# Kernel tuning notes

Measured on AMD Instinct MI355X. Metric: run time of the kernel, lower is better.

## Reference

```python
"""Hybrid decoder layer with parallel head groups (Hymba-style integration).

One layer (DEPTH = 1) over the residual stream x: (BATCH, SEQ, D_MODEL) float32.
  h   = RMSNorm(x)
  P   = h @ w_in            single combined input projection, columns partitioned into
        [NSA q | NSA k/v for compressed, selected, window branches | NSA branch gates | gMLP u,v]
  A   = native sparse attention head group (16 query heads, 4 KV groups, ALiBi, QK-norm)
  Bm  = chunked gMLP spatial-gating head group (8 channel groups, causal 128x128 mixing per group)
  x   = x + concat(A, Bm) @ w_out
  x   = x + ConvFFN(RMSNorm(x))   gated MLP with causal depthwise conv (width 3) before the activation
Output: (BATCH, SEQ, D_MODEL).
"""
import numpy as np
import jax
import jax.numpy as jnp
from jax import lax

D_MODEL = 2048
BATCH = 4
SEQ = 4096
DEPTH = 1

D_MIX = D_MODEL
NSA_HEADS = 16
NSA_KV_GROUPS = 4
NSA_REP = NSA_HEADS // NSA_KV_GROUPS
HEAD_DIM = 64
NSA_WIDTH = NSA_HEADS * HEAD_DIM
GMLP_WIDTH = D_MIX - NSA_WIDTH
GMLP_GROUPS = 8
GMLP_GROUP_DIM = GMLP_WIDTH // GMLP_GROUPS
GMLP_CHUNK = 128
CMP_BLOCK = 32
CMP_STRIDE = 16
CMP_HIDDEN = 256
SEL_BLOCK = 64
SEL_TOPK = 16
WINDOW = 512
Q_BLOCK = 128
N_BRANCH = 3
Q_COLS = NSA_WIDTH
KV_COLS = NSA_KV_GROUPS * HEAD_DIM
GATE_COLS = NSA_HEADS * N_BRANCH
IN_COLS = Q_COLS + 6 * KV_COLS + GATE_COLS + 2 * GMLP_WIDTH
D_FF = 5632
CONV_WIDTH = 3
NORM_EPS = 1e-6
LN_EPS = 1e-5
NEG_BIG = -1e30
SEL_BIG = 1e9


def _rms_norm(x, w):
    xf = x.astype(jnp.float32)
    y = xf * lax.rsqrt(jnp.mean(xf * xf, axis=-1, keepdims=True) + NORM_EPS)
    return (y * w.astype(jnp.float32)).astype(x.dtype)


def _layer_norm(x, w, b):
    xf = x.astype(jnp.float32)
    mu = jnp.mean(xf, axis=-1, keepdims=True)
    var = jnp.mean(jnp.square(xf - mu), axis=-1, keepdims=True)
    y = (xf - mu) * lax.rsqrt(var + LN_EPS)
    return (y * w.astype(jnp.float32) + b.astype(jnp.float32)).astype(x.dtype)


def _masked_softmax(s, mask):
    s = jnp.where(mask, s, NEG_BIG)
    m = jnp.max(s, axis=-1, keepdims=True)
    e = jnp.where(mask, jnp.exp(s - m), 0.0)
    return e / jnp.maximum(jnp.sum(e, axis=-1, keepdims=True), 1e-30)


def _alibi_slopes(n):
    return np.power(2.0, -8.0 * np.arange(1, n + 1) / n).astype(np.float32)


def _cmp_sel_overlap(n_cmp, n_sel):
    start = np.arange(n_cmp)[:, None] * CMP_STRIDE
    s0 = np.arange(n_sel)[None, :] * SEL_BLOCK
    return ((start < s0 + SEL_BLOCK) & (start + CMP_BLOCK > s0)).astype(np.float32)


def _compress(raw, idx, pos, w1, w2):
    blk = raw[:, idx] + pos[None, None, :, None, :]
    b, n, l, g, d = blk.shape
    blk = blk.transpose(0, 3, 1, 2, 4).reshape(b, g, n, l * d)
    return jax.nn.gelu(blk @ w1) @ w2


def _nsa(q, kc_raw, vc_raw, ks, vs, kw, vw, gate_logits, q_norm_w, k_norm_w, cmp_pos, cmp_w1, cmp_w2):
    B, T, _ = q.shape
    G, R, Dh = NSA_KV_GROUPS, NSA_REP, HEAD_DIM
    n_cmp = (T - CMP_BLOCK) // CMP_STRIDE + 1
    n_sel = T // SEL_BLOCK
    k_sel = min(SEL_TOPK, n_sel)
    n_qb = T // Q_BLOCK

    q = _rms_norm(q.reshape(B, T, NSA_HEADS, Dh), q_norm_w) * (Dh ** -0.5)
    q = q.reshape(B, T, G, R, Dh).transpose(0, 2, 3, 1, 4)
    gates = jax.nn.sigmoid(gate_logits.astype(jnp.float32))
    gates = gates.reshape(B, T, G, R, N_BRANCH).transpose(0, 2, 3, 1, 4)

    def kv_heads(a):
        return a.reshape(B, T, G, Dh)

    idx_c = np.arange(n_cmp)[:, None] * CMP_STRIDE + np.arange(CMP_BLOCK)[None, :]
    kc = _rms_norm(_compress(kv_heads(kc_raw), idx_c, cmp_pos[0], cmp_w1[0], cmp_w2[0]), k_norm_w[0])
    vc = _compress(kv_heads(vc_raw), idx_c, cmp_pos[1], cmp_w1[1], cmp_w2[1])
    cmp_end = jnp.asarray(idx_c[:, -1].astype(np.int32))
    cmp_center = jnp.asarray(idx_c.mean(axis=1).astype(np.float32))
    overlap = jnp.asarray(_cmp_sel_overlap(n_cmp, n_sel))

    ks = _rms_norm(kv_heads(ks), k_norm_w[1]).transpose(0, 2, 1, 3).reshape(B, G, n_sel, SEL_BLOCK, Dh)
    vs = kv_heads(vs).transpose(0, 2, 1, 3).reshape(B, G, n_sel, SEL_BLOCK, Dh)

    pad = ((0, 0), (0, 0), (WINDOW, 0), (0, 0))
    kw = jnp.pad(_rms_norm(kv_heads(kw), k_norm_w[2]).transpose(0, 2, 1, 3), pad)
    vw = jnp.pad(kv_heads(vw).transpose(0, 2, 1, 3), pad)

    slopes = jnp.asarray(_alibi_slopes(NSA_HEADS).reshape(G, R))[None, :, :, None, None]
    b_idx = jnp.arange(B)[:, None, None, None]
    g_idx = jnp.arange(G)[None, :, None, None]
    sel_off = jnp.arange(SEL_BLOCK, dtype=jnp.int32)
    win_off = jnp.arange(WINDOW + Q_BLOCK, dtype=jnp.int32)
    blk_ids = jnp.arange(n_sel, dtype=jnp.int32)

    def attend_block(qb):
        q0 = qb * Q_BLOCK
        qblk = lax.dynamic_slice_in_dim(q, q0, Q_BLOCK, axis=3)
        gblk = lax.dynamic_slice_in_dim(gates, q0, Q_BLOCK, axis=3)
        t = q0 + jnp.arange(Q_BLOCK, dtype=jnp.int32)
        tf = t.astype(jnp.float32)

        s_c = jnp.einsum('bgrqd,bgnd->bgrqn', qblk, kc).astype(jnp.float32)
        s_c = s_c - slopes * (tf[:, None] - cmp_center[None, :])
        p_c = _masked_softmax(s_c, cmp_end[None, :] <= t[:, None])
        o_c = jnp.einsum('bgrqn,bgnd->bgrqd', p_c.astype(vc.dtype), vc)

        imp = jnp.einsum('bgrqn,nj->bgqj', p_c, overlap)
        cur = t[:, None] // SEL_BLOCK
        valid = blk_ids[None, :] <= cur
        forced = (blk_ids[None, :] == 0) | (blk_ids[None, :] == cur) | (blk_ids[None, :] == cur - 1)
        score = jnp.where(valid, jnp.where(forced, SEL_BIG, imp), -SEL_BIG)
        top_val, top_idx = lax.top_k(score, k_sel)
        kg = ks[b_idx, g_idx, top_idx]
        vg = vs[b_idx, g_idx, top_idx]
        pos = top_idx[..., None] * SEL_BLOCK + sel_off
        m_s = (top_val > -0.5 * SEL_BIG)[..., None] & (pos <= t[:, None, None])
        s_s = jnp.einsum('bgrqd,bgqkld->bgrqkl', qblk, kg).astype(jnp.float32)
        s_s = s_s - slopes[..., None] * (tf[:, None, None] - pos.astype(jnp.float32))[:, :, None]
        n_keys = k_sel * SEL_BLOCK
        p_s = _masked_softmax(s_s.reshape(B, G, R, Q_BLOCK, n_keys),
                              m_s.reshape(B, G, 1, Q_BLOCK, n_keys)).reshape(s_s.shape)
        o_s = jnp.einsum('bgrqkl,bgqkld->bgrqd', p_s.astype(vg.dtype), vg)

        kwb = lax.dynamic_slice_in_dim(kw, q0, WINDOW + Q_BLOCK, axis=2)
        vwb = lax.dynamic_slice_in_dim(vw, q0, WINDOW + Q_BLOCK, axis=2)
        posw = q0 - WINDOW + win_off
        dist = t[:, None] - posw[None, :]
        m_w = (posw[None, :] >= 0) & (dist >= 0) & (dist < WINDOW)
        s_w = jnp.einsum('bgrqd,bgkd->bgrqk', qblk, kwb).astype(jnp.float32)
        s_w = s_w - slopes * dist.astype(jnp.float32)
        p_w = _masked_softmax(s_w, m_w)
        o_w = jnp.einsum('bgrqk,bgkd->bgrqd', p_w.astype(vwb.dtype), vwb)

        o = gblk[..., 0:1] * o_c + gblk[..., 1:2] * o_s + gblk[..., 2:3] * o_w
        return o.astype(q.dtype)

    out = lax.map(attend_block, jnp.arange(n_qb, dtype=jnp.int32))
    return out.transpose(1, 0, 4, 2, 3, 5).reshape(B, T, NSA_WIDTH)


def _spatial_gating(z, ln_w, ln_b, sw, sb):
    B, T, _ = z.shape
    u, v = jnp.split(jax.nn.gelu(z), 2, axis=-1)
    v = _layer_norm(v, ln_w, ln_b)
    v = v.reshape(B, T // GMLP_CHUNK, GMLP_CHUNK, GMLP_GROUPS, GMLP_GROUP_DIM)
    causal = jnp.tril(jnp.ones((GMLP_CHUNK, GMLP_CHUNK), dtype=bool))
    w = jnp.where(causal[None], sw, jnp.zeros_like(sw))
    v_mix = jnp.einsum('gts,bnsgc->bntgc', w, v) + sb.T[None, None, :, :, None]
    return u * v_mix.reshape(B, T, GMLP_WIDTH)


def _conv_ffn(x, w_up, conv_w, conv_b, w_down):
    h = x @ w_up
    T = h.shape[1]
    hp = jnp.pad(h, ((0, 0), (CONV_WIDTH - 1, 0), (0, 0)))
    h = conv_b + sum(conv_w[k] * hp[:, k:k + T] for k in range(CONV_WIDTH))
    gate, up = jnp.split(h, 2, axis=-1)
    return (jax.nn.silu(gate) * up) @ w_down


def setup_inputs(seed: int = 0) -> dict:
    key = jax.random.key(seed)
    ks = jax.random.split(key, 18)
    f32 = jnp.float32
    nrm = lambda k, shape, s: jax.random.normal(k, shape, f32) * s
    return {
        "x": nrm(ks[0], (BATCH, SEQ, D_MODEL), 1.0),
        "attn_norm_w": 1.0 + nrm(ks[1], (D_MODEL,), 0.02),
        "w_in": nrm(ks[2], (D_MODEL, IN_COLS), D_MODEL ** -0.5),
        "q_norm_w": 1.0 + nrm(ks[3], (HEAD_DIM,), 0.02),
        "k_norm_w": 1.0 + nrm(ks[4], (N_BRANCH, HEAD_DIM), 0.02),
        "cmp_pos": nrm(ks[5], (2, CMP_BLOCK, HEAD_DIM), 0.1),
        "cmp_w1": nrm(ks[6], (2, CMP_BLOCK * HEAD_DIM, CMP_HIDDEN), (CMP_BLOCK * HEAD_DIM) ** -0.5),
        "cmp_w2": nrm(ks[7], (2, CMP_HIDDEN, HEAD_DIM), CMP_HIDDEN ** -0.5),
        "gmlp_ln_w": 1.0 + nrm(ks[8], (GMLP_WIDTH,), 0.02),
        "gmlp_ln_b": nrm(ks[9], (GMLP_WIDTH,), 0.02),
        "spatial_w": nrm(ks[10], (GMLP_GROUPS, GMLP_CHUNK, GMLP_CHUNK), 0.5 * GMLP_CHUNK ** -0.5),
        "spatial_b": 1.0 + nrm(ks[11], (GMLP_GROUPS, GMLP_CHUNK), 0.1),
        "w_out": nrm(ks[12], (D_MIX, D_MODEL), D_MIX ** -0.5),
        "ffn_norm_w": 1.0 + nrm(ks[13], (D_MODEL,), 0.02),
        "w_up": nrm(ks[14], (D_MODEL, 2 * D_FF), D_MODEL ** -0.5),
        "conv_w": nrm(ks[15], (CONV_WIDTH, 2 * D_FF), CONV_WIDTH ** -0.5),
        "conv_b": nrm(ks[16], (2 * D_FF,), 0.02),
        "w_down": nrm(ks[17], (D_FF, D_MODEL), D_FF ** -0.5),
    }


def reference(x, attn_norm_w, w_in, q_norm_w, k_norm_w, cmp_pos, cmp_w1, cmp_w2, gmlp_ln_w, gmlp_ln_b,
              spatial_w, spatial_b, w_out, ffn_norm_w, w_up, conv_w, conv_b, w_down):
    splits = [int(c) for c in np.cumsum([Q_COLS] + [KV_COLS] * 6 + [GATE_COLS])]
    for _ in range(DEPTH):
        h = _rms_norm(x, attn_norm_w)
        proj = h @ w_in
        q, kc, vc, ksl, vsl, kwn, vwn, gl, z = jnp.split(proj, splits, axis=-1)
        a = _nsa(q, kc, vc, ksl, vsl, kwn, vwn, gl, q_norm_w, k_norm_w, cmp_pos, cmp_w1, cmp_w2)
        b = _spatial_gating(z, gmlp_ln_w, gmlp_ln_b, spatial_w, spatial_b)
        x = x + jnp.concatenate([a, b], axis=-1) @ w_out
        x = x + _conv_ffn(_rms_norm(x, ffn_norm_w), w_up, conv_w, conv_b, w_down)
    return x
```

## Files before the change

kernel.hip:

```cpp
#include <hip/hip_runtime.h>
#include <cstdio>
#include <cstdint>

constexpr int D_MODEL = 2048, BATCH = 4, SEQ = 4096, MTOK = BATCH * SEQ;
constexpr int IN_COLS = 4656, NPROJ = 4864;
constexpr int D_FF = 5632, N_UP = 2 * D_FF;
constexpr int NBG = 16;
constexpr size_t KVSZ = (size_t)NBG * SEQ * 64;
constexpr float LOG2E = 1.4426950408889634f;

constexpr size_t MiB = 1u << 20;
constexpr size_t WS_CTL = 0;
constexpr size_t WS_WIN = 1 * MiB, WS_WOUT = 20 * MiB, WS_WUP = 28 * MiB, WS_WDOWN = 72 * MiB, WS_W1C = 94 * MiB;
constexpr size_t WS_SMALL = 96 * MiB;
constexpr size_t SM_BIASP = 0, SM_BIAS1 = 65536, SM_R2 = 131072, SM_W2T = 196608  , SM_SWB = 262144  ;
constexpr size_t WS_XN = 97 * MiB;
constexpr size_t WS_Q = 161 * MiB;
constexpr size_t WS_KV6 = 193 * MiB;
constexpr size_t WS_U = 241 * MiB, WS_GV = 273 * MiB;
constexpr size_t WS_GATES = 305 * MiB;
constexpr size_t WS_VSTAT = 308 * MiB;
constexpr size_t WS_KC = 310 * MiB, WS_VC = 310 * MiB + 524288;
constexpr size_t WS_HC = 311 * MiB;
constexpr size_t WS_AB = 315 * MiB;
constexpr size_t WS_SSQ = 379 * MiB;
constexpr size_t WS_G = 161 * MiB;
constexpr size_t WS_HID = 381 * MiB;
constexpr size_t WS_HLAST = 381 * MiB, WS_FIRST = 388 * MiB;
constexpr size_t WS_END = 469 * MiB;

#define LAS __attribute__((address_space(3)))
typedef unsigned short bf16_t;
typedef unsigned u32x4_t __attribute__((ext_vector_type(4)));
typedef unsigned u32x2_t __attribute__((ext_vector_type(2)));
typedef float f32x4_t __attribute__((ext_vector_type(4)));

__device__ __forceinline__ float bf2f(unsigned short h) { return __uint_as_float(((unsigned)h) << 16); }
__device__ __forceinline__ unsigned f2bf(float f) { unsigned u = __float_as_uint(f); return (u + 0x7fffu + ((u >> 16) & 1u)) >> 16; }
__device__ __forceinline__ unsigned pk2(float lo, float hi) { return f2bf(lo) | (f2bf(hi) << 16); }
__device__ __forceinline__ float gelu_tanh(float x) {
    const float u = 0.7978845608028654f * (x + 0.044715f * x * x * x);
    const float e = __builtin_amdgcn_exp2f(-2.8853900817779268f * u);
    return x * __builtin_amdgcn_rcpf(1.0f + e);
}
__device__ __forceinline__ float sigmoidf_(float x) { return __builtin_amdgcn_rcpf(1.0f + __builtin_amdgcn_exp2f(-LOG2E * x)); }
__device__ __forceinline__ float wave_sum(float v) {
#pragma unroll
    for (int o = 1; o < 64; o <<= 1) v += __shfl_xor(v, o);
    return v;
}
__device__ __forceinline__ void unpack8(u32x4_t r, float (&f)[8]) {
    f[0] = __uint_as_float(r.x << 16); f[1] = __uint_as_float(r.x & 0xffff0000u);
    f[2] = __uint_as_float(r.y << 16); f[3] = __uint_as_float(r.y & 0xffff0000u);
    f[4] = __uint_as_float(r.z << 16); f[5] = __uint_as_float(r.z & 0xffff0000u);
    f[6] = __uint_as_float(r.w << 16); f[7] = __uint_as_float(r.w & 0xffff0000u);
}

__device__ __forceinline__ int fresh_lane() { unsigned z_ = 0u; asm volatile("" : "+v"(z_)); return (int)__builtin_amdgcn_mbcnt_hi(~0u, __builtin_amdgcn_mbcnt_lo(~0u, z_)); }
__device__ __forceinline__ int fresh_tid(int wave_s) { return wave_s * 64 + fresh_lane(); }
namespace pg8 {
#define PG8_LAS __attribute__((address_space(3)))
typedef unsigned short bf16_t;
typedef short bf16x8 __attribute__((ext_vector_type(8)));
typedef float f32x4 __attribute__((ext_vector_type(4)));
typedef unsigned u32x4 __attribute__((ext_vector_type(4)));
constexpr int BM = 256, BK = 64, HALF = 128, HTB = HALF * BK * 2  , STAGE_BYTES = 8 * HTB, NXCD = 8, WGM = 8;

__host__ __device__ __forceinline__ int lds_byte(int r, int c) { const int st = (r >> 4) * 2 + (c >> 5), rr = r & 15, cc = c & 31, ob = rr * 64 + cc * 2; return st * 1024 + (ob ^ (((ob >> 9) & 1) << 5)); }
__host__ __device__ __forceinline__ void stage_rc(int b, int& R, int& C) { const int st = b / 1024, sb = b % 1024, swz = sb ^ (((sb >> 9) & 1) << 5); R = (st >> 1) * 16 + swz / 64; C = (st & 1) * 32 + (swz % 64) / 2; }
__host__ __device__ __forceinline__ int perm32(int rho) { const int n = rho >> 4, i = rho & 15; return 8 * (i >> 2) + 4 * n + (i & 3); }

struct Unit { int pm, pn; };
struct Gemm { const bf16_t* A; const bf16_t* Bt; int M, N, K, lda; };

struct StaticOrder {
    int nM, nN, nwg, G, c;
    __host__ __device__ void init(int M, int N, int G_, int c_) { nM = M / BM; nN = N / BM; nwg = nM * nN; G = G_; c = c_; }
    __host__ __device__ bool next(int i, Unit& u) const {
        const long L = (long)i * G + c; if (L >= nwg) return false;
        int wgid = (int)L; { const int q = nwg / NXCD, r = nwg % NXCD, xcd = wgid % NXCD, off = wgid / NXCD; wgid = (xcd < r ? xcd * (q + 1) : r * (q + 1) + (xcd - r) * q) + off; }
        const int nig = WGM * nN, gid = wgid / nig, fm = gid * WGM, gsz = (nM - fm) < WGM ? (nM - fm) : WGM;
        u.pm = fm + ((wgid % nig) % gsz); u.pn = (wgid % nig) / gsz; return true;
    }
    __device__ __forceinline__ void a_ready(const Unit&) const {}
    __device__ __forceinline__ void done(const Unit&) const {}
};

__device__ __forceinline__ unsigned cvt_pk_bf16(float lo, float hi) { unsigned r; asm volatile("v_cvt_pk_bf16_f32 %0, %1, %2" : "=v"(r) : "v"(lo), "v"(hi)); return r; }

struct EpiProj {
    static constexpr bool PERM = true, AFTER_DRAIN = false;
    bf16_t* Q; bf16_t* KV6; bf16_t* U; bf16_t* GV; float* GATES; float* VSTAT; const float* q_norm_w; const float* k_norm_w;
    __device__ __forceinline__ void operator()(const f32x4 (&acc)[2][2][4][2], const Unit& u, int wr, int wc, int fr, int fq) const {
        const int pn = u.pn, row0 = u.pm * BM + wr * 64 + fr;
        if (pn < 10) {
            const bool normed = (pn < 4) || pn == 6 || pn == 8;
            const float* w = pn < 4 ? q_norm_w : (k_norm_w + (pn == 6 ? 64 : 128));
            const float sc = pn < 4 ? 0.125f * LOG2E : 1.0f;
            f32x4 wv[2][2];
#pragma unroll
            for (int bj = 0; bj < 2; ++bj)
#pragma unroll
                for (int n = 0; n < 2; ++n) wv[bj][n] = normed ? (*(const f32x4*)(w + 32 * bj + 8 * fq + 4 * n)) * sc : (f32x4){1.f, 1.f, 1.f, 1.f};
#pragma unroll
            for (int ai = 0; ai < 2; ++ai)
#pragma unroll
                for (int m = 0; m < 4; ++m) {
                    const int row = row0 + ai * HALF + m * 16;
                    float r = 1.f;
                    if (normed) {
                        float ss = 0.f;
#pragma unroll
                        for (int bj = 0; bj < 2; ++bj)
#pragma unroll
                            for (int n = 0; n < 2; ++n) { const f32x4 x = acc[ai][bj][m][n]; ss += (x[0] * x[0] + x[1] * x[1]) + (x[2] * x[2] + x[3] * x[3]); }
                        ss += __shfl_xor(ss, 16); ss += __shfl_xor(ss, 32);
                        r = __builtin_amdgcn_rsqf(ss * (1.0f / 64.0f) + 1e-6f);
                    }
                    bf16_t* dst;
                    if (pn < 4) dst = Q + (size_t)row * 1024 + pn * 256 + wc * 64 + 8 * fq;
                    else { const int b = row >> 12, t = row & 4095; dst = KV6 + (size_t)(pn - 4) * KVSZ + ((size_t)((b * 4 + wc) * 4096 + t)) * 64 + 8 * fq; }
#pragma unroll
                    for (int bj = 0; bj < 2; ++bj) {
                        const f32x4 v0 = acc[ai][bj][m][0] * r * wv[bj][0], v1 = acc[ai][bj][m][1] * r * wv[bj][1];
                        u32x4 o; o.x = cvt_pk_bf16(v0[0], v0[1]); o.y = cvt_pk_bf16(v0[2], v0[3]); o.z = cvt_pk_bf16(v1[0], v1[1]); o.w = cvt_pk_bf16(v1[2], v1[3]);
                        *(u32x4*)(dst + 32 * bj) = o;
                    }
                }
        } else if (pn < 18) {
            const bool isv = pn >= 14; const int ct = isv ? pn - 14 : pn - 10;
            bf16_t* base = (isv ? GV : U) + ct * 256 + wc * 64 + 8 * fq;
#pragma unroll
            for (int ai = 0; ai < 2; ++ai)
#pragma unroll
                for (int m = 0; m < 4; ++m) {
                    const int row = row0 + ai * HALF + m * 16; float s1 = 0.f, s2 = 0.f;
#pragma unroll
                    for (int bj = 0; bj < 2; ++bj) {
                        f32x4 v0 = acc[ai][bj][m][0], v1 = acc[ai][bj][m][1];
#pragma unroll
                        for (int e = 0; e < 4; ++e) { v0[e] = gelu_tanh(v0[e]); v1[e] = gelu_tanh(v1[e]); s1 += v0[e] + v1[e]; s2 += v0[e] * v0[e] + v1[e] * v1[e]; }
                        u32x4 o; o.x = cvt_pk_bf16(v0[0], v0[1]); o.y = cvt_pk_bf16(v0[2], v0[3]); o.z = cvt_pk_bf16(v1[0], v1[1]); o.w = cvt_pk_bf16(v1[2], v1[3]);
                        *(u32x4*)(base + (size_t)row * 1024 + 32 * bj) = o;
                    }
                    if (isv) {
                        s1 += __shfl_xor(s1, 16); s1 += __shfl_xor(s1, 32); s2 += __shfl_xor(s2, 16); s2 += __shfl_xor(s2, 32);
                        if (fq == 0) { float* p = VSTAT + ((size_t)row * 16 + ct * 4 + wc) * 2; p[0] = s1; p[1] = s2; }
                    }
                }
        } else {
            if (wc == 0) {
#pragma unroll
                for (int ai = 0; ai < 2; ++ai)
#pragma unroll
                    for (int m = 0; m < 4; ++m) {
                        const int row = row0 + ai * HALF + m * 16;
#pragma unroll
                        for (int bj = 0; bj < 2; ++bj)
#pragma unroll
                            for (int n = 0; n < 2; ++n) {
                                const int L = 32 * bj + 8 * fq + 4 * n;
                                if (L < 48) { f32x4 v = acc[ai][bj][m][n]; f32x4 o; o[0] = sigmoidf_(v[0]); o[1] = sigmoidf_(v[1]); o[2] = sigmoidf_(v[2]); o[3] = sigmoidf_(v[3]); *(f32x4*)(GATES + (size_t)row * 48 + L) = o; }
                            }
                    }
            }
        }
    }
};
struct EpiRes1 {
    static constexpr bool PERM = false, AFTER_DRAIN = false;
    const float* x; float* out; bf16_t* X1b; float* SSQ;
    __device__ __forceinline__ void operator()(const f32x4 (&acc)[2][2][4][2], const Unit& u, int wr, int wc, int fr, int fq) const {
        const int row0 = u.pm * BM + wr * 64 + fr, col0 = u.pn * BM + wc * 32 + 4 * fq;
#pragma unroll
        for (int ai = 0; ai < 2; ++ai)
#pragma unroll
            for (int m = 0; m < 4; ++m) { const int row = row0 + ai * HALF + m * 16; const size_t off = (size_t)row * D_MODEL + col0; float ss = 0.f;
#pragma unroll
                for (int bj = 0; bj < 2; ++bj)
#pragma unroll
                    for (int n = 0; n < 2; ++n) { const size_t o2 = off + bj * HALF + n * 16; const f32x4 v = *(const f32x4*)(x + o2) + acc[ai][bj][m][n];
                        ss += (v[0] * v[0] + v[1] * v[1]) + (v[2] * v[2] + v[3] * v[3]);
                        u32x2_t w; w.x = cvt_pk_bf16(v[0], v[1]); w.y = cvt_pk_bf16(v[2], v[3]); *(u32x2_t*)(X1b + o2) = w; }
                ss += __shfl_xor(ss, 16); ss += __shfl_xor(ss, 32);
                if (fq == 0) SSQ[(size_t)row * 32 + u.pn * 4 + wc] = ss; }
    }
};
struct EpiDown {
    static constexpr bool PERM = false, AFTER_DRAIN = false;
    float* out; const bf16_t* X1b;
    __device__ __forceinline__ void operator()(const f32x4 (&acc)[2][2][4][2], const Unit& u, int wr, int wc, int fr, int fq) const {
        const int row0 = u.pm * BM + wr * 64 + fr, col0 = u.pn * BM + wc * 32 + 4 * fq;
#pragma unroll
        for (int ai = 0; ai < 2; ++ai)
#pragma unroll
            for (int m = 0; m < 4; ++m) { const size_t off = (size_t)(row0 + ai * HALF + m * 16) * D_MODEL + col0;
#pragma unroll
                for (int bj = 0; bj < 2; ++bj)
#pragma unroll
                    for (int n = 0; n < 2; ++n) { const u32x2_t w = *(const u32x2_t*)(X1b + off + bj * HALF + n * 16);
                        f32x4 v; v[0] = __uint_as_float(w.x << 16); v[1] = __uint_as_float(w.x & 0xffff0000u); v[2] = __uint_as_float(w.y << 16); v[3] = __uint_as_float(w.y & 0xffff0000u);
                        *(f32x4*)(out + off + bj * HALF + n * 16) = v + acc[ai][bj][m][n]; } }
    }
};
__device__ __forceinline__ unsigned f2bf_(float f) { unsigned u = __float_as_uint(f); return (u + 0x7fffu + ((u >> 16) & 1u)) >> 16; }
struct EpiUpConv {
    static constexpr bool PERM = true, AFTER_DRAIN = false;
    bf16_t* G; const float* SSQ; const float* cw; const float* cb; float* HLAST; float* FIRST; PG8_LAS unsigned char* xlds;
    __device__ __forceinline__ void operator()(const f32x4 (&acc)[2][2][4][2], const Unit& u, int wr, int wc, int fr_in, int fq_in) const {
        (void)fr_in; (void)fq_in;
        unsigned z_ = 0u; asm volatile("" : "+v"(z_));
        const int lane_ = (int)__builtin_amdgcn_mbcnt_hi(~0u, __builtin_amdgcn_mbcnt_lo(~0u, z_)); const int fr = lane_ & 15, fq = lane_ >> 4;
        const int row0 = u.pm * BM + wr * 64 + fr;
        PG8_LAS float* X = (PG8_LAS float*)xlds;
        const unsigned tile = (unsigned)(u.pm * (N_UP / 256) + u.pn);
        PG8_LAS float* R2L = X + 3072;
        { const int t_ = (wr * 4 + wc) * 64 + fq * 16 + fr;
          if (t_ < 256) { const f32x4* sp = (const f32x4*)(SSQ + (size_t)(u.pm * BM + t_) * 32); f32x4 a = sp[0];
#pragma unroll
              for (int i = 1; i < 8; ++i) a += sp[i];
              R2L[t_] = __builtin_amdgcn_rsqf(((a[0] + a[1]) + (a[2] + a[3])) * (1.0f / D_MODEL) + 1e-6f); } }
        asm volatile("s_waitcnt vmcnt(0) lgkmcnt(0)" ::: "memory"); __builtin_amdgcn_s_barrier(); asm volatile("" ::: "memory");
        const int lrow0 = wr * 64 + fr;
        if (fr >= 14) {
#pragma unroll
            for (int ai = 0; ai < 2; ++ai) { const int sg = 2 * ai + wr; const float r3 = R2L[lrow0 + ai * HALF + 48];
#pragma unroll
                for (int bj = 0; bj < 2; ++bj)
#pragma unroll
                    for (int n = 0; n < 2; ++n) { const f32x4 h = acc[ai][bj][3][n] * r3;
                        *(PG8_LAS f32x4*)(X + ((sg * 4 + wc) * 2 + (fr - 14)) * 64 + bj * 32 + 8 * fq + 4 * n) = h;
                        if (ai == 1 && wr == 1) *(f32x4*)(HLAST + (unsigned)((tile * 2 + (fr - 14)) * 256 + bj * HALF + wc * 32 + 8 * fq + 4 * n)) = h; } }
        }
        PG8_LAS float* Wl = X + 2048;
        { const int t_ = (wr * 4 + wc) * 64 + fq * 16 + fr;
#pragma unroll
          for (int i2 = 0; i2 < 2; ++i2) { const int i = t_ + 512 * i2, k = i >> 8, p = i & 255, c = (p < 128 ? 0 : D_FF - 128) + u.pn * 128 + p;
              Wl[i] = k < 3 ? cw[(unsigned)(k * N_UP + c)] : cb[(unsigned)c]; } }
        asm volatile("s_waitcnt vmcnt(0) lgkmcnt(0)" ::: "memory"); __builtin_amdgcn_s_barrier(); asm volatile("" ::: "memory");
        const int cbase = u.pn * 128 + wc * 32 + 8 * fq;
        const bool seq_start = (u.pm & 15) == 0;
#pragma unroll
        for (int ai = 0; ai < 2; ++ai) {
            const int sg = 2 * ai + wr;
            float rs[4];
#pragma unroll
            for (int m = 0; m < 4; ++m) rs[m] = R2L[lrow0 + ai * HALF + m * 16];
            const bool defer = (ai == 0) && (wr == 0) && !seq_start && (fr < 2);
#pragma unroll
            for (int n = 0; n < 2; ++n) {
                unsigned pk[4][2];
#pragma unroll
                for (int e = 0; e < 4; ++e) {
                    asm volatile("" ::: "memory"); __builtin_amdgcn_sched_barrier(0);
                    PG8_LAS const float* wp = Wl + wc * 32 + 8 * fq + 4 * n + e;
                    const float wg0 = wp[0], wg1 = wp[256], wg2 = wp[512], bg = wp[768], wu0 = wp[128], wu1 = wp[384], wu2 = wp[640], bu = wp[896];
                    float hg1 = 0.f, hg2 = 0.f, hu1 = 0.f, hu2 = 0.f;
                    if (ai == 1 || wr == 1) { PG8_LAS const float* xp = X + (((sg - 1) * 4 + wc) * 2) * 64 + 8 * fq + 4 * n + e; hg2 = xp[0]; hg1 = xp[64]; hu2 = xp[32]; hu1 = xp[96]; }
                    float ag = hg1, bgp = fr == 0 ? hg2 : hg1, au = hu1, bup = fr == 0 ? hu2 : hu1;
#pragma unroll
                    for (int m = 0; m < 4; ++m) {
                        const float vg = acc[ai][0][m][n][e] * rs[m], vu = acc[ai][1][m][n][e] * rs[m];
                        const float rg1 = __uint_as_float(__builtin_amdgcn_update_dpp(0u, __float_as_uint(vg), 0x121, 0xf, 0xf, false)), rg2 = __uint_as_float(__builtin_amdgcn_update_dpp(0u, __float_as_uint(vg), 0x122, 0xf, 0xf, false));
                        const float ru1 = __uint_as_float(__builtin_amdgcn_update_dpp(0u, __float_as_uint(vu), 0x121, 0xf, 0xf, false)), ru2 = __uint_as_float(__builtin_amdgcn_update_dpp(0u, __float_as_uint(vu), 0x122, 0xf, 0xf, false));
                        const float pg1 = fr >= 1 ? rg1 : ag, pg2 = fr >= 2 ? rg2 : bgp, pu1 = fr >= 1 ? ru1 : au, pu2 = fr >= 2 ? ru2 : bup;
                        const float cg = bg + wg0 * pg2 + wg1 * pg1 + wg2 * vg, cu = bu + wu0 * pu2 + wu1 * pu1 + wu2 * vu;
                        if (m == 0 && defer) { float* fp = FIRST + (unsigned)((tile * 2 + fr) * 256 + wc * 32 + 8 * fq + 4 * n + e); fp[0] = cg; fp[HALF] = cu; }
                        const unsigned hb = f2bf_(cg * sigmoidf_(cg) * cu);
                        if ((e & 1) == 0) pk[m][e >> 1] = hb; else pk[m][e >> 1] |= hb << 16;
                        ag = rg1; bgp = rg2; au = ru1; bup = ru2;
                    }
                }
#pragma unroll
                for (int m = 0; m < 4; ++m)
                    if (!(m == 0 && defer)) { u32x2_t o; o.x = pk[m][0]; o.y = pk[m][1]; *(u32x2_t*)(G + (unsigned)((row0 + ai * HALF + m * 16) * D_FF + cbase + 4 * n)) = o; }
            }
        }
    }
};
template <class Epi, class Sched, bool ALIGN_EPI = false, bool SP2 = false>
__device__ __forceinline__ void gemm_phase(PG8_LAS unsigned char* lds, const Gemm g, const Sched& S, const Epi& E, const int wave_s) {
    const int tid = fresh_tid(wave_s), wid = wave_s, lane = tid & 63,
          wr = wid >> 2, wc = wid & 3, fr = lane & 15, fq = lane >> 4;
    const int K = g.K, nt = K / BK;
    unsigned voffA[2], voffB[2];
#pragma unroll
    for (int i = 0; i < 2; ++i) { int R, C; stage_rc(tid * 16 + i * 8192, R, C); const int Rb = Epi::PERM ? ((R & ~31) + perm32(R & 31)) : R;
        voffA[i] = (unsigned)(R * g.lda + C) * 2u; voffB[i] = (unsigned)(Rb * K + C) * 2u; }
    const size_t kstep = (size_t)(BK * 2);
    const size_t hstepA = (size_t)HALF * g.lda * 2, hstepB = (size_t)HALF * K * 2;
    const size_t tstepA = 2 * hstepA, tstepB = 2 * hstepB;
    const unsigned ldsw = (unsigned)wid * 1024u;
    const int aoff = lds_byte(wr * 64 + fr, fq * 8), boff = lds_byte(wc * 32 + fr, fq * 8);
#define PG8_SA(b, h) (((b) * 2 + (h)) * HTB)
#define PG8_SB(b, h) ((4 + (b) * 2 + (h)) * HTB)
#define PG8_STAGE(bufoff, gbase, voff) do { _Pragma("unroll") for (int _i = 0; _i < 2; ++_i) \
        __builtin_amdgcn_global_load_lds((const unsigned*)((const char*)(gbase) + (voff)[_i]), (PG8_LAS unsigned*)(lds + (bufoff) + ldsw + _i * 8192), 16, 0, 0); } while (0)
#define PG8_LDA(dst, b, h) do { _Pragma("unroll") for (int m = 0; m < 4; ++m) _Pragma("unroll") for (int k = 0; k < 2; ++k) dst[m][k] = *(const PG8_LAS bf16x8*)(lds + PG8_SA(b, h) + aoff + m * 2048 + k * 1024); } while (0)
#define PG8_LDB(dst, b, h) do { _Pragma("unroll") for (int n = 0; n < 2; ++n) _Pragma("unroll") for (int k = 0; k < 2; ++k) dst[n][k] = *(const PG8_LAS bf16x8*)(lds + PG8_SB(b, h) + boff + n * 2048 + k * 1024); } while (0)
#define PG8_MMA(ai, bj, At, Bt) do { __builtin_amdgcn_s_setprio(1); _Pragma("unroll") for (int m = 0; m < 4; ++m) _Pragma("unroll") for (int n = 0; n < 2; ++n) _Pragma("unroll") for (int k = 0; k < 2; ++k) \
        acc[ai][bj][m][n] = __builtin_amdgcn_mfma_f32_16x16x32_bf16(Bt[n][k], At[m][k], acc[ai][bj][m][n], 0, 0, 0); __builtin_amdgcn_s_setprio(0); } while (0)
#define PG8_WAIT_V(n) asm volatile("s_waitcnt vmcnt(" #n ")" ::: "memory")
#define PG8_WAIT_L(n) asm volatile("s_waitcnt lgkmcnt(" #n ")" ::: "memory")
#define PG8_BAR __builtin_amdgcn_s_barrier()
#define PG8_SCHED __builtin_amdgcn_sched_barrier(0)
    Unit cur, nxt; int ui = 0;
    if (!S.next(0, cur)) return;
    f32x4 acc[2][2][4][2];
#pragma unroll
    for (int a = 0; a < 2; ++a)
#pragma unroll
        for (int b = 0; b < 2; ++b)
#pragma unroll
            for (int m = 0; m < 4; ++m)
#pragma unroll
                for (int n = 0; n < 2; ++n) acc[a][b][m][n] = (f32x4){0.f, 0.f, 0.f, 0.f};
    bf16x8 At[4][2], B0[2][2], B1[2][2];
    const char* cA = (const char*)g.A + (size_t)cur.pm * tstepA; const char* cB = (const char*)g.Bt + (size_t)cur.pn * tstepB;
    S.a_ready(cur);
    if constexpr (SP2) {
        PG8_STAGE(PG8_SB(0, 0), cB, voffB); PG8_STAGE(PG8_SB(0, 1), cB + hstepB, voffB); PG8_STAGE(PG8_SA(0, 0), cA, voffA); PG8_STAGE(PG8_SA(0, 1), cA + hstepA, voffA);
        if (wr == 1) PG8_BAR;
        PG8_WAIT_V(2); PG8_BAR;
        PG8_STAGE(PG8_SB(1, 0), cB + kstep, voffB); PG8_STAGE(PG8_SA(1, 0), cA + kstep, voffA); PG8_STAGE(PG8_SB(1, 1), cB + hstepB + kstep, voffB);
        PG8_WAIT_V(6); PG8_BAR;
    } else {
        PG8_STAGE(PG8_SB(0, 0), cB, voffB); PG8_STAGE(PG8_SA(0, 0), cA, voffA); PG8_STAGE(PG8_SB(0, 1), cB + hstepB, voffB); PG8_STAGE(PG8_SA(0, 1), cA + hstepA, voffA);
        if (wr == 1) PG8_BAR;
        PG8_WAIT_V(4); PG8_BAR;
        PG8_STAGE(PG8_SB(1, 0), cB + kstep, voffB); PG8_STAGE(PG8_SA(1, 0), cA + kstep, voffA); PG8_STAGE(PG8_SB(1, 1), cB + hstepB + kstep, voffB);
        PG8_WAIT_V(6); PG8_BAR;
    }
    for (;;) {
        const bool has_next = S.next(ui + 1, nxt);
        const char* nA = has_next ? (const char*)g.A + (size_t)nxt.pm * tstepA : cA; const char* nB = has_next ? (const char*)g.Bt + (size_t)nxt.pn * tstepB : cB;
        for (int t = 0; t < nt; t += 2) {
            const bool last = (t == nt - 2);
            const char* a1 = cA + (size_t)(t + 1) * kstep;
            const char* a2 = last ? nA : cA + (size_t)(t + 2) * kstep; const char* b2 = last ? nB : cB + (size_t)(t + 2) * kstep;
            const char* a3 = a2 + kstep; const char* b3 = b2 + kstep;
            if (last && has_next) S.a_ready(nxt);
            if constexpr (SP2) {
            PG8_LDB(B0, 0, 0); PG8_LDB(B1, 0, 1); PG8_SCHED; PG8_LDA(At, 0, 0); PG8_STAGE(PG8_SA(1, 1), a1 + hstepA, voffA);
            PG8_WAIT_V(8); PG8_WAIT_L(0); PG8_BAR; PG8_MMA(0, 0, At, B0); PG8_MMA(0, 1, At, B1); PG8_BAR; PG8_SCHED;
            PG8_LDA(At, 0, 1); PG8_STAGE(PG8_SB(0, 0), b2, voffB); PG8_STAGE(PG8_SB(0, 1), b2 + hstepB, voffB); PG8_STAGE(PG8_SA(0, 0), a2, voffA);
            PG8_WAIT_V(8); PG8_WAIT_L(0); PG8_BAR; PG8_MMA(1, 0, At, B0); PG8_MMA(1, 1, At, B1); PG8_BAR; PG8_SCHED;
            PG8_LDB(B0, 1, 0); PG8_LDB(B1, 1, 1); PG8_SCHED; PG8_LDA(At, 1, 0); PG8_STAGE(PG8_SA(0, 1), a2 + hstepA, voffA);
            PG8_WAIT_V(8); PG8_WAIT_L(0); PG8_BAR; PG8_MMA(0, 0, At, B0); PG8_MMA(0, 1, At, B1); PG8_BAR; PG8_SCHED;
            PG8_LDA(At, 1, 1); PG8_STAGE(PG8_SB(1, 0), b3, voffB); PG8_STAGE(PG8_SB(1, 1), b3 + hstepB, voffB); PG8_STAGE(PG8_SA(1, 0), a3, voffA);
            PG8_WAIT_V(8); PG8_WAIT_L(0); PG8_BAR; PG8_MMA(1, 0, At, B0); PG8_MMA(1, 1, At, B1); PG8_BAR; PG8_SCHED;
            } else {
            PG8_LDB(B0, 0, 0); PG8_SCHED; PG8_LDA(At, 0, 0); PG8_STAGE(PG8_SA(1, 1), a1 + hstepA, voffA);
            PG8_WAIT_L(8); PG8_BAR; PG8_WAIT_L(0); PG8_MMA(0, 0, At, B0); PG8_BAR; PG8_SCHED;
            PG8_LDB(B1, 0, 1); PG8_STAGE(PG8_SB(0, 0), b2, voffB);
            PG8_BAR; PG8_WAIT_L(0); PG8_MMA(0, 1, At, B1); PG8_BAR;
            PG8_LDA(At, 0, 1); PG8_STAGE(PG8_SA(0, 0), a2, voffA);
            PG8_BAR; PG8_WAIT_L(0); PG8_MMA(1, 0, At, B0); PG8_BAR; PG8_SCHED;
            PG8_STAGE(PG8_SB(0, 1), b2 + hstepB, voffB);
            PG8_WAIT_V(6); PG8_BAR; PG8_MMA(1, 1, At, B1); PG8_BAR;
            PG8_LDB(B0, 1, 0); PG8_SCHED; PG8_LDA(At, 1, 0); PG8_STAGE(PG8_SA(0, 1), a2 + hstepA, voffA);
            PG8_WAIT_L(8); PG8_BAR; PG8_WAIT_L(0); PG8_MMA(0, 0, At, B0); PG8_BAR; PG8_SCHED;
            PG8_LDB(B1, 1, 1); PG8_STAGE(PG8_SB(1, 0), b3, voffB);
            PG8_BAR; PG8_WAIT_L(0); PG8_MMA(0, 1, At, B1); PG8_BAR;
            PG8_LDA(At, 1, 1); PG8_STAGE(PG8_SA(1, 0), a3, voffA);
            PG8_BAR; PG8_WAIT_L(0); PG8_MMA(1, 0, At, B0); PG8_BAR; PG8_SCHED;
            PG8_STAGE(PG8_SB(1, 1), b3 + hstepB, voffB);
            PG8_WAIT_V(6); PG8_BAR; PG8_MMA(1, 1, At, B1); PG8_BAR;
            }
        }
        if constexpr (ALIGN_EPI) { if (wr == 0) PG8_BAR; }
        if constexpr (!Epi::AFTER_DRAIN) { E(acc, cur, wr, wc, fr, fq); S.done(cur); }
        if (!has_next) break;
#pragma unroll
        for (int a = 0; a < 2; ++a)
#pragma unroll
            for (int b = 0; b < 2; ++b)
#pragma unroll
                for (int m = 0; m < 4; ++m)
#pragma unroll
                    for (int n = 0; n < 2; ++n) acc[a][b][m][n] = (f32x4){0.f, 0.f, 0.f, 0.f};
        cur = nxt; cA = nA; cB = nB; ++ui;
        if constexpr (ALIGN_EPI) { if (wr == 1) PG8_BAR; }
    }
    PG8_WAIT_V(0);
    if constexpr (!ALIGN_EPI) { if (wr == 0) PG8_BAR; }
    PG8_BAR;
    if constexpr (Epi::AFTER_DRAIN) { E.fused(acc, cur, wr, wc, fr, fq, lds, wid, lane); S.done(cur); }
#undef PG8_SA
#undef PG8_SB
#undef PG8_STAGE
#undef PG8_LDA
#undef PG8_LDB
#undef PG8_MMA
#undef PG8_WAIT_V
#undef PG8_WAIT_L
#undef PG8_BAR
#undef PG8_SCHED
}
}
constexpr int NWAVES = 8;
template <class RowMap>
__device__ __forceinline__ void transpose_item(const float* __restrict__ W, int K, int N, bf16_t* WT, const float* __restrict__ kscale, RowMap rm, LAS float* scr, int item, int lane) {
    const int nblk = (N + 31) / 32, kb = item / nblk, nb = item % nblk, k0 = 64 * kb, n0 = 32 * nb;
    const int nr = n0 + (lane & 31);
    float v[32];
#pragma unroll
    for (int i = 0; i < 32; ++i) { const int kk = 2 * i + (lane >> 5); v[i] = (nr < N) ? W[(size_t)(k0 + kk) * N + nr] : 0.f; }
    if (kscale) {
#pragma unroll
        for (int i = 0; i < 32; ++i) v[i] *= kscale[k0 + 2 * i + (lane >> 5)];
    }
#pragma unroll
    for (int i = 0; i < 32; ++i) scr[(2 * i + (lane >> 5)) * 33 + (lane & 31)] = v[i];
    asm volatile("s_waitcnt lgkmcnt(0)" ::: "memory");
    const int c = lane & 7;
#pragma unroll
    for (int j = 0; j < 4; ++j) { const int nl = (lane >> 3) + 8 * j, n = n0 + nl;
        if (n < N) { const LAS float* s = scr + (8 * c) * 33 + nl;
            u32x4_t o; o.x = pk2(s[0 * 33], s[1 * 33]); o.y = pk2(s[2 * 33], s[3 * 33]); o.z = pk2(s[4 * 33], s[5 * 33]); o.w = pk2(s[6 * 33], s[7 * 33]);
            *(u32x4_t*)(WT + (size_t)rm(n) * K + k0 + 8 * c) = o; } }
    asm volatile("s_waitcnt lgkmcnt(0)" ::: "memory");
}
struct RmIdent { __device__ __forceinline__ int operator()(int n) const { return n; } };
struct RmWin {
    __device__ __forceinline__ int operator()(int c) const {
        const int nc = c < 2560 ? c : (c < 2608 ? 4608 + (c - 2560) : 2560 + (c - 2608));
        const int tile = nc >> 8, L = nc & 255, wc = L >> 6, bj = (L >> 5) & 1, j = L & 31;
        return tile * 256 + 128 * bj + 32 * wc + j;
    }
};
struct RmWup {
    __device__ __forceinline__ int operator()(int c) const { const int up = c >= D_FF, cc = up ? c - D_FF : c; return (cc >> 7) * 256 + up * 128 + (cc & 127); }
};

struct Ptrs {
    const float* in[18]; float* out; unsigned char* ws;
};

__device__ __forceinline__ void p0_prologue(const Ptrs& P, LAS unsigned char* lds, int vcu, int G, const int wave) {
    const int lane = fresh_lane();
    LAS float* scr = (LAS float*)(lds + wave * 16384);
    const int gw = vcu * NWAVES + wave, NGW = G * NWAVES;
    unsigned char* ws = P.ws;
    bf16_t* WinT = (bf16_t*)(ws + WS_WIN); bf16_t* WoutT = (bf16_t*)(ws + WS_WOUT); bf16_t* WupT = (bf16_t*)(ws + WS_WUP); bf16_t* WdownT = (bf16_t*)(ws + WS_WDOWN); bf16_t* W1cT = (bf16_t*)(ws + WS_W1C);
    const float* x = P.in[0]; const float* attn_norm_w = P.in[1]; const float* w_in = P.in[2]; const float* cmp_pos = P.in[5]; const float* cmp_w1 = P.in[6];
    const float* w_out = P.in[12]; const float* ffn_norm_w = P.in[13]; const float* w_up = P.in[14]; const float* w_down = P.in[17];
    constexpr int I_IN = 32 * 146, I_UP = 32 * 352, I_W1 = 32 * 8, I_W2 = 4 * 2;
    constexpr int NITEMS = I_IN + I_UP + 2 * I_W1 + 2 * I_W2;
    (void)w_out; (void)w_down; (void)WoutT; (void)WdownT;
    for (int it = gw; it < NITEMS; it += NGW) {
        int r = it;
        if (r < I_IN) { transpose_item(w_in, 2048, IN_COLS, WinT, nullptr, RmWin(), scr, r, lane); continue; } r -= I_IN;
        if (r < I_UP) { transpose_item(w_up, 2048, N_UP, WupT, ffn_norm_w, RmWup(), scr, r, lane); continue; } r -= I_UP;
        if (r < I_W1) { transpose_item(cmp_w1, 2048, 256, W1cT, nullptr, RmIdent(), scr, r, lane); continue; } r -= I_W1;
        if (r < I_W1) { transpose_item(cmp_w1 + (size_t)2048 * 256, 2048, 256, W1cT + (size_t)256 * 2048, nullptr, RmIdent(), scr, r, lane); continue; } r -= I_W1;
        { const int kv = r >= I_W2 ? 1 : 0; transpose_item(P.in[7] + (size_t)kv * 256 * 64, 256, 64, (bf16_t*)(ws + WS_SMALL + SM_W2T) + (size_t)kv * 64 * 256, nullptr, RmIdent(), scr, r - kv * I_W2, lane); }
    }
    for (int i = gw * 64 + lane; i < 8 * 16384; i += NGW * 64) { const int t = (i >> 7) & 127, sx = i & 127; ((bf16_t*)(ws + WS_SMALL + SM_SWB))[i] = (bf16_t)(sx <= t ? f2bf(P.in[10][i]) : 0u); }
    for (int p = gw; p < 256; p += NGW) {
        const int L = 64 * ((p >> 5) & 3) + 32 * (p >> 7) + (p & 31);
        if (L >= 48) { u32x4_t z = {0u, 0u, 0u, 0u}; u32x4_t* d = (u32x4_t*)(WinT + (size_t)(18 * 256 + p) * 2048);
#pragma unroll
            for (int j = 0; j < 4; ++j) d[lane + 64 * j] = z; }
    }
    bf16_t* XN = (bf16_t*)(ws + WS_XN);
    for (int m = gw; m < MTOK; m += 2 * NGW) {
        const int m2 = m + NGW;
        const f32x4_t* xr = (const f32x4_t*)(x + (size_t)m * D_MODEL) + lane;
        const f32x4_t* xr2 = (const f32x4_t*)(x + (size_t)(m2 < MTOK ? m2 : m) * D_MODEL) + lane;
        f32x4_t v[8], v2[8]; float s = 0.f, s2 = 0.f;
#pragma unroll
        for (int j = 0; j < 8; ++j) { v[j] = xr[64 * j]; v2[j] = xr2[64 * j]; }
#pragma unroll
        for (int j = 0; j < 8; ++j) { s += (v[j][0] * v[j][0] + v[j][1] * v[j][1]) + (v[j][2] * v[j][2] + v[j][3] * v[j][3]); s2 += (v2[j][0] * v2[j][0] + v2[j][1] * v2[j][1]) + (v2[j][2] * v2[j][2] + v2[j][3] * v2[j][3]); }
        const float r = __builtin_amdgcn_rsqf(wave_sum(s) * (1.0f / D_MODEL) + 1e-6f), r2 = __builtin_amdgcn_rsqf(wave_sum(s2) * (1.0f / D_MODEL) + 1e-6f);
        u32x2_t* o8 = (u32x2_t*)(XN + (size_t)m * D_MODEL) + lane; u32x2_t* o82 = (u32x2_t*)(XN + (size_t)m2 * D_MODEL) + lane;
#pragma unroll
        for (int j = 0; j < 8; ++j) { const f32x4_t w = ((const f32x4_t*)attn_norm_w)[lane + 64 * j];
            u32x2_t o; o.x = pk2(v[j][0] * r * w[0], v[j][1] * r * w[1]); o.y = pk2(v[j][2] * r * w[2], v[j][3] * r * w[3]); o8[64 * j] = o;
            if (m2 < MTOK) { u32x2_t q; q.x = pk2(v2[j][0] * r2 * w[0], v2[j][1] * r2 * w[1]); q.y = pk2(v2[j][2] * r2 * w[2], v2[j][3] * r2 * w[3]); o82[64 * j] = q; } }
    }
    float* BIASP = (float*)(ws + WS_SMALL + SM_BIASP);
    for (int it = gw; it < 64; it += NGW) {
        const int kv = it >> 5, kc = it & 31; f32x4_t a = {0.f, 0.f, 0.f, 0.f};
        const float* pp = cmp_pos + kv * 2048 + kc * 64; const float* w1 = cmp_w1 + ((size_t)kv * 2048 + kc * 64) * 256;
        for (int k = 0; k < 64; ++k) { const f32x4_t w = ((const f32x4_t*)(w1 + (size_t)k * 256))[lane]; a += w * pp[k]; }
        ((f32x4_t*)(BIASP + (size_t)it * 256))[lane] = a;
    }
}

__device__ __forceinline__ void p1_tail_transposes(const Ptrs& P, LAS unsigned char* lds, int vb, int nb, const int wave) {
    const int lane = fresh_lane();
    LAS float* scr = (LAS float*)(lds + wave * 16384);
    const int gw = vb * NWAVES + wave, NGW = nb * NWAVES;
    unsigned char* ws = P.ws;
    constexpr int I_OUT = 32 * 64, I_DOWN = 88 * 64;
    for (int it = gw; it < I_OUT + I_DOWN; it += NGW) {
        if (it < I_OUT) transpose_item(P.in[12], 2048, 2048, (bf16_t*)(ws + WS_WOUT), nullptr, RmIdent(), scr, it, lane);
        else transpose_item(P.in[17], D_FF, 2048, (bf16_t*)(ws + WS_WDOWN), nullptr, RmIdent(), scr, it - I_OUT, lane);
    }
}

__device__ __forceinline__ void bias1_stage(unsigned char* ws, int idx  ) {
    const float* BIASP = (const float*)(ws + WS_SMALL + SM_BIASP); float* BIAS1 = (float*)(ws + WS_SMALL + SM_BIAS1);
    const int kv = idx >> 8, j = idx & 255; float s = 0.f;
    for (int kc = 0; kc < 32; ++kc) s += BIASP[(size_t)(kv * 32 + kc) * 256 + j];
    BIAS1[idx] = s;
}
namespace nsa {
using bf16x8 = __attribute__((ext_vector_type(8))) short;
using s16x4 = __attribute__((ext_vector_type(4))) short;
using f32x16 = __attribute__((ext_vector_type(16))) float;
typedef float f32x2_t __attribute__((ext_vector_type(2))); typedef __bf16 bf16x2_t __attribute__((ext_vector_type(2)));
constexpr int L_K = 0, L_V = 16384, L_WSF = 32768, L_OST = 34816, L_IMP = 100352, L_MASK = 116736, L_WU = 117248, L_END = 117312;
constexpr int SLOTB = 8192;
constexpr float THR = 8.0f;
#define NSA_SBAR() __builtin_amdgcn_sched_barrier(0)
__device__ __forceinline__ int crow(int r, int hi) { return (r & 3) + 8 * (r >> 2) + 4 * hi; }
__device__ __forceinline__ void glds16(const void* gbase  , unsigned voff  , unsigned lds_dst) { unsigned keep;
    asm volatile("s_mov_b32 %0, m0\n\ts_mov_b32 m0, %3\n\ts_nop 0\n\tglobal_load_lds_dwordx4 %1, %2\n\ts_mov_b32 m0, %0" : "=&s"(keep) : "v"(voff), "s"(gbase), "s"(lds_dst) : "memory"); }
__device__ __forceinline__ unsigned cvtpk_s(float lo, float hi) { f32x2_t v = {lo, hi}; bf16x2_t b = __builtin_convertvector(v, bf16x2_t); return __builtin_bit_cast(unsigned, b); }
#define NSA_WAIT_BAR() asm volatile("s_waitcnt vmcnt(0) lgkmcnt(0)\n\ts_barrier" ::: "memory")

__device__ __forceinline__ void qkt(f32x16& p0, f32x16& p1, LAS const char* Kslot, const bf16x8 (&qr)[4], int r32, int hi) {
    LAS const char* kb = Kslot + hi * 1024 + r32 * 16;
#pragma unroll
    for (int d0 = 0; d0 < 4; ++d0) {
        const bf16x8 b0 = *(LAS const bf16x8*)(kb + d0 * 2048);
        const bf16x8 b1 = *(LAS const bf16x8*)(kb + d0 * 2048 + 512);
        p0 = __builtin_amdgcn_mfma_f32_32x32x16_bf16(b0, qr[d0], p0, 0, 0, 0); p1 = __builtin_amdgcn_mfma_f32_32x32x16_bf16(b1, qr[d0], p1, 0, 0, 0);
    }
}
struct VFrag { s16x4 lo[2][4], hi[2][4]; };
__device__ __forceinline__ void vload(VFrag& f, int vb) {
#pragma unroll
    for (int d0 = 0; d0 < 2; ++d0)
#pragma unroll
        for (int ks = 0; ks < 4; ++ks) {
            asm volatile("ds_read_b64_tr_b16 %0,%1 offset:%c2" : "=&v"(f.lo[d0][ks]) : "v"(vb), "i"(d0 * 4096 + ks * 1024) : "memory");
            asm volatile("ds_read_b64_tr_b16 %0,%1 offset:%c2" : "=&v"(f.hi[d0][ks]) : "v"(vb), "i"(d0 * 4096 + ks * 1024 + 512) : "memory"); }
}
__device__ __forceinline__ void pvmma(f32x16 (&o)[2], VFrag& f, bf16x8 pa0, bf16x8 pa1, bf16x8 pa2, bf16x8 pa3) {
    asm volatile("s_waitcnt lgkmcnt(0)" : "+v"(f.lo[0][0]), "+v"(f.lo[0][1]), "+v"(f.lo[0][2]), "+v"(f.lo[0][3]), "+v"(f.hi[0][0]), "+v"(f.hi[0][1]), "+v"(f.hi[0][2]), "+v"(f.hi[0][3]) :: "memory");
    asm volatile("" : "+v"(f.lo[1][0]), "+v"(f.lo[1][1]), "+v"(f.lo[1][2]), "+v"(f.lo[1][3]), "+v"(f.hi[1][0]), "+v"(f.hi[1][1]), "+v"(f.hi[1][2]), "+v"(f.hi[1][3]));
    NSA_SBAR();
#pragma unroll
    for (int d0 = 0; d0 < 2; ++d0) {
#define NSA_PK(k) (bf16x8){f.lo[d0][k][0], f.lo[d0][k][1], f.lo[d0][k][2], f.lo[d0][k][3], f.hi[d0][k][0], f.hi[d0][k][1], f.hi[d0][k][2], f.hi[d0][k][3]}
        o[d0] = __builtin_amdgcn_mfma_f32_32x32x16_bf16(pa0, NSA_PK(0), o[d0], 0, 0, 0);
        o[d0] = __builtin_amdgcn_mfma_f32_32x32x16_bf16(pa1, NSA_PK(1), o[d0], 0, 0, 0);
        o[d0] = __builtin_amdgcn_mfma_f32_32x32x16_bf16(pa2, NSA_PK(2), o[d0], 0, 0, 0);
        o[d0] = __builtin_amdgcn_mfma_f32_32x32x16_bf16(pa3, NSA_PK(3), o[d0], 0, 0, 0);
#undef NSA_PK
    }
}
__device__ __forceinline__ void pv(f32x16 (&o)[2], int vb, bf16x8 pa0, bf16x8 pa1, bf16x8 pa2, bf16x8 pa3) { VFrag f; vload(f, vb); pvmma(o, f, pa0, pa1, pa2, pa3); }
__device__ __forceinline__ float rowmax32(const f32x16& p0, const f32x16& p1) {
    float a = __builtin_fmaxf(p0[0], p1[0]);
#pragma unroll
    for (int r = 1; r < 16; ++r) a = __builtin_fmaxf(a, __builtin_fmaxf(p0[r], p1[r]));
    auto rr = __builtin_amdgcn_permlane32_swap(__float_as_uint(a), __float_as_uint(a), false, false);
    return __builtin_fmaxf(__uint_as_float(rr[0]), __uint_as_float(rr[1]));
}
struct State { float m, l; f32x16 o[2]; };
__device__ __forceinline__ void state_init(State& s) { s.m = -1e30f; s.l = 0.f; s.o[0] = f32x16{}; s.o[1] = f32x16{}; }

template <int BMUL, int MASK, bool LOADV>
__device__ __forceinline__ void tile_scores(f32x16& p0, f32x16& p1, LAS const char* Kslot, const bf16x8 (&qr)[4], const f32x16& bk, float c0, float b32, int lim, int r32, int hi, VFrag& vf, int vb) {
#pragma unroll
    for (int r = 0; r < 16; ++r) { const float b = (BMUL == 1) ? bk[r] + c0 : __builtin_fmaf(bk[r], (float)BMUL, c0); p0[r] = b; p1[r] = b + b32; }
    qkt(p0, p1, Kslot, qr, r32, hi);
    if (LOADV) vload(vf, vb);
    const int limh = lim - 4 * hi;
#pragma unroll
    for (int r = 0; r < 16; ++r) {
        const int kk = (r & 3) + 8 * (r >> 2);
        if (MASK == 1) { if (!(kk <= limh)) p0[r] = -INFINITY; if (!(kk + 32 <= limh)) p1[r] = -INFINITY; }
        if (MASK == 2) { if (!(kk > limh)) p0[r] = -INFINITY; if (!(kk + 32 > limh)) p1[r] = -INFINITY; }
        if (MASK == 3) { if (!(kk < limh)) p0[r] = -INFINITY; if (!(kk + 32 < limh)) p1[r] = -INFINITY; }
    }
}
__device__ __forceinline__ float tile_ref(const State& st, float rb0, bool rowlive) { return (st.m < -1e29f && rowlive) ? rb0 : st.m; }
__device__ __forceinline__ void tile_softmax_pv(State& st, f32x16& p0, f32x16& p1, float mref, VFrag& vf, LAS float* wsf, int r32, int hi) {
    float a0 = p0[0], a1 = p1[0];
#pragma unroll
    for (int r = 1; r < 16; ++r) { a0 = __builtin_fmaxf(a0, p0[r]); a1 = __builtin_fmaxf(a1, p1[r]); }
    float mx = __builtin_fmaxf(a0, a1);
    { auto rr = __builtin_amdgcn_permlane32_swap(__float_as_uint(mx), __float_as_uint(mx), false, false); mx = __builtin_fmaxf(__uint_as_float(rr[0]), __uint_as_float(rr[1])); }
    if (__any(mx > THR)) {
        const float dl = __builtin_fmaxf(mx, 0.f), alpha = __builtin_amdgcn_exp2f(-dl);
        mref += dl; st.l *= alpha;
        if (hi == 0) wsf[r32] = alpha;
        asm volatile("s_waitcnt lgkmcnt(0)" ::: "memory");
#pragma unroll
        for (int r = 0; r < 16; ++r) { const float a = wsf[crow(r, hi)]; st.o[0][r] *= a; st.o[1][r] *= a; p0[r] -= dl; p1[r] -= dl; }
    }
    st.m = mref;
    float ls = 0.f;
#pragma unroll
    for (int r = 0; r < 16; ++r) { p0[r] = __builtin_amdgcn_exp2f(p0[r]); p1[r] = __builtin_amdgcn_exp2f(p1[r]); ls += p0[r] + p1[r]; }
    st.l += ls;
    u32x4_t pw0, pw1, pw2, pw3;
    pw0 = (u32x4_t){cvtpk_s(p0[0], p0[1]), cvtpk_s(p0[2], p0[3]), cvtpk_s(p0[4], p0[5]), cvtpk_s(p0[6], p0[7])};
    pw1 = (u32x4_t){cvtpk_s(p0[8], p0[9]), cvtpk_s(p0[10], p0[11]), cvtpk_s(p0[12], p0[13]), cvtpk_s(p0[14], p0[15])};
    pw2 = (u32x4_t){cvtpk_s(p1[0], p1[1]), cvtpk_s(p1[2], p1[3]), cvtpk_s(p1[4], p1[5]), cvtpk_s(p1[6], p1[7])};
    pw3 = (u32x4_t){cvtpk_s(p1[8], p1[9]), cvtpk_s(p1[10], p1[11]), cvtpk_s(p1[12], p1[13]), cvtpk_s(p1[14], p1[15])};
    pvmma(st.o, vf, __builtin_bit_cast(bf16x8, pw0), __builtin_bit_cast(bf16x8, pw1), __builtin_bit_cast(bf16x8, pw2), __builtin_bit_cast(bf16x8, pw3));
}
template <bool FIRST>
__device__ __forceinline__ void fold_branch(LAS float* ostg, State& st, float gate, LAS float* wsf, int r32, int hi) {
    float l = st.l;
    { auto rr = __builtin_amdgcn_permlane32_swap(__float_as_uint(l), __float_as_uint(l), false, false); l = __uint_as_float(rr[0]) + __uint_as_float(rr[1]); }
    const float f = l > 0.f ? gate / l : 0.f;
    asm volatile("s_waitcnt lgkmcnt(0)" ::: "memory");
    if (hi == 0) wsf[r32] = f;
    asm volatile("s_waitcnt lgkmcnt(0)" ::: "memory");
#pragma unroll
    for (int r = 0; r < 16; ++r) { const int orow = crow(r, hi); const float a = wsf[orow];
#pragma unroll
        for (int d0 = 0; d0 < 2; ++d0) { LAS float* p = ostg + orow * 64 + d0 * 32 + r32; if (FIRST) *p = st.o[d0][r] * a; else *p += st.o[d0][r] * a; } }
    asm volatile("s_waitcnt lgkmcnt(0)" ::: "memory");
}

__device__ __forceinline__ void nsa_unit(const Ptrs& P, LAS unsigned char* lds, int bg, int qt, const int wave_s) {
    unsigned char* ws = P.ws;
    const int lane = fresh_lane(), r32 = lane & 31, hi = lane >> 5; const int wid = wave_s;
    const int b = bg >> 2, g = bg & 3, t0 = 64 * qt;
    const int tl = 8 * wid + (r32 >> 2), hq = r32 & 3;
    const size_t m0 = (size_t)b * SEQ + t0;
    const bf16_t* Q = (const bf16_t*)(ws + WS_Q); const bf16_t* KV6 = (const bf16_t*)(ws + WS_KV6);
    const bf16_t* KSb = KV6 + 2 * KVSZ + (size_t)bg * SEQ * 64; const bf16_t* VSb = KV6 + 3 * KVSZ + (size_t)bg * SEQ * 64;
    const bf16_t* KWb = KV6 + 4 * KVSZ + (size_t)bg * SEQ * 64; const bf16_t* VWb = KV6 + 5 * KVSZ + (size_t)bg * SEQ * 64;
    const bf16_t* KCb = (const bf16_t*)(ws + WS_KC) + (size_t)bg * 256 * 64; const bf16_t* VCb = (const bf16_t*)(ws + WS_VC) + (size_t)bg * 256 * 64;
    const float* GATES = (const float*)(ws + WS_GATES); bf16_t* AB = (bf16_t*)(ws + WS_AB);
    const unsigned lds0 = (unsigned)(uintptr_t)lds;
    LAS float* wsf = (LAS float*)(lds + L_WSF) + wid * 64;
    LAS float* IMP = (LAS float*)(lds + L_IMP);
    LAS unsigned* MASK = (LAS unsigned*)(lds + L_MASK); LAS unsigned* WU = (LAS unsigned*)(lds + L_WU);
    const int koff = lane * 64 + wid * 8, voff = (16 * (wid & 3) + (lane >> 2)) * 64 + (wid >> 2) * 32 + (lane & 3) * 8;
    const unsigned kdst = lds0 + L_K + wid * 1024, vdst = lds0 + L_V + wid * 1024;
#define NSA_DMA_K(base, tile, slot) glds16((base) + (size_t)(tile) * 4096, (unsigned)koff * 2u, (unsigned)__builtin_amdgcn_readfirstlane(kdst + (slot) * SLOTB))
#define NSA_DMA_V(base, tile, slot) glds16((base) + (size_t)(tile) * 4096, (unsigned)voff * 2u, (unsigned)__builtin_amdgcn_readfirstlane(vdst + (slot) * SLOTB))
    const int vb0 = (int)(lds0 + L_V) + ((lane >> 4) & 1) * 32 + (lane & 3) * 8 + (4 * hi + ((lane & 15) >> 2)) * 64;
    LAS const char* Kbase = (LAS const char*)(lds + L_K);
    bf16x8 qr[4];
    { const bf16_t* qp = Q + (m0 + tl) * 1024 + (4 * g + hq) * 64 + hi * 8;
#pragma unroll
      for (int d0 = 0; d0 < 4; ++d0) qr[d0] = *(const bf16x8*)(qp + d0 * 16); }
    const float sl2 = __builtin_amdgcn_exp2f(-0.5f * (float)(4 * g + hq + 1)) * LOG2E;
    f32x16 bk;
#pragma unroll
    for (int r = 0; r < 16; ++r) bk[r] = sl2 * (float)((r & 3) + 8 * (r >> 2));
    const float b32t = 32.0f * sl2, b32c = 512.0f * sl2, hoff_t = 4.0f * (float)hi * sl2, hoff_c = 64.0f * (float)hi * sl2;
    float gate[3];
    { const float* gp = GATES + (m0 + tl) * 48 + (4 * g + hq) * 3; gate[0] = gp[0]; gate[1] = gp[1]; gate[2] = gp[2]; }
    LAS float* ostg = (LAS float*)(lds + L_OST) + wid * 2048;
    State st;
    f32x16 p0, p1;

    int tc = 0;
    VFrag vf;
    const int nvmax = (t0 + 63 >= 31) ? ((t0 + 63 - 31) >> 4) + 1 : 0;
    const int nct = (nvmax + 63) >> 6;
    const int tq = t0 + tl, nv = tq >= 31 ? ((tq - 31) >> 4) + 1 : 0;
    {
        state_init(st);
        const int j0 = qt >= 8 ? qt - 8 : 0, nt = qt - j0 + 1;
        NSA_DMA_K(KWb, j0, 0); NSA_DMA_V(VWb, j0, 0); NSA_WAIT_BAR();
        for (int i = 0; i < nt; ++i) {
            const int j = j0 + i, slot = (tc + i) & 1;
            if (i + 1 < nt) { NSA_DMA_K(KWb, j + 1, slot ^ 1); NSA_DMA_V(VWb, j + 1, slot ^ 1); }
            else { NSA_DMA_K(KCb, 0, slot ^ 1); NSA_DMA_V(VCb, 0, slot ^ 1); }
            const float rb0 = sl2 * (float)(64 * j - t0), mref = tile_ref(st, rb0, true), c0 = rb0 + hoff_t - mref;
            if (j == qt) tile_scores<1, 1, true>(p0, p1, Kbase + slot * SLOTB, qr, bk, c0, b32t, tl, r32, hi, vf, vb0 + slot * SLOTB);
            else if (j == qt - 8) tile_scores<1, 2, true>(p0, p1, Kbase + slot * SLOTB, qr, bk, c0, b32t, tl, r32, hi, vf, vb0 + slot * SLOTB);
            else tile_scores<1, 0, true>(p0, p1, Kbase + slot * SLOTB, qr, bk, c0, b32t, 0, r32, hi, vf, vb0 + slot * SLOTB);
            tile_softmax_pv(st, p0, p1, mref, vf, wsf, r32, hi);
            NSA_WAIT_BAR();
        }
        tc += nt;
        fold_branch<true>(ostg, st, gate[2], wsf, r32, hi);
    }
    {
        state_init(st);
        for (int c = 0; c < nct; ++c) {
            const int slot = (tc + c) & 1;
            if (c + 1 < nct) { NSA_DMA_K(KCb, c + 1, slot ^ 1); NSA_DMA_V(VCb, c + 1, slot ^ 1); }
            else if (qt >= 16) { NSA_DMA_K(KCb, 0, slot ^ 1); }
            else { NSA_DMA_K(KSb, 0, slot ^ 1); NSA_DMA_V(VSb, 0, slot ^ 1); }
            const float rb0 = sl2 * ((float)(1024 * c - t0) + 15.5f), mref = tile_ref(st, rb0, true), c0 = rb0 + hoff_c - mref;
            tile_scores<16, 3, true>(p0, p1, Kbase + slot * SLOTB, qr, bk, c0, b32c, nv - 64 * c, r32, hi, vf, vb0 + slot * SLOTB);
            tile_softmax_pv(st, p0, p1, mref, vf, wsf, r32, hi);
            NSA_WAIT_BAR();
        }
        tc += nct;
    }
    const float mc_fin = st.m; float lc = st.l;
    fold_branch<false>(ostg, st, gate[0], wsf, r32, hi);
    if (qt >= 16) {
        { auto rr = __builtin_amdgcn_permlane32_swap(__float_as_uint(lc), __float_as_uint(lc), false, false); lc = __uint_as_float(rr[0]) + __uint_as_float(rr[1]); }
        const float invl = lc > 0.f ? 1.0f / lc : 0.f;
        float carry = 0.f;
        for (int c = 0; c < nct; ++c) {
            const int slot = (tc + c) & 1;
            if (c + 1 < nct) { NSA_DMA_K(KCb, c + 1, slot ^ 1); }
            else { NSA_DMA_K(KSb, 0, slot ^ 1); NSA_DMA_V(VSb, 0, slot ^ 1); }
            const float c0 = sl2 * ((float)(1024 * c - t0) + 15.5f) + hoff_c - mc_fin;
            tile_scores<16, 3, false>(p0, p1, Kbase + slot * SLOTB, qr, bk, c0, b32c, nv - 64 * c, r32, hi, vf, 0);
#pragma unroll
            for (int r = 0; r < 16; ++r) { p0[r] = __builtin_amdgcn_exp2f(p0[r]) * invl; p1[r] = __builtin_amdgcn_exp2f(p1[r]) * invl; }
            float imp0[4], imp1[4], pl0[4], pl1[4];
#pragma unroll
            for (int a = 0; a < 4; ++a) {
                imp0[a] = (p0[4 * a] + p0[4 * a + 1]) + (p0[4 * a + 2] + p0[4 * a + 3]); imp1[a] = (p1[4 * a] + p1[4 * a + 1]) + (p1[4 * a + 2] + p1[4 * a + 3]);
                pl0[a] = __shfl_xor(p0[4 * a + 3], 32); pl1[a] = __shfl_xor(p1[4 * a + 3], 32);
            }
            if (hi) {
#pragma unroll
                for (int a = 0; a < 4; ++a) { imp0[a] += pl0[a]; imp1[a] += pl1[a]; }
            } else {
                imp0[0] += carry; imp1[0] += pl0[3];
#pragma unroll
                for (int a = 1; a < 4; ++a) { imp0[a] += pl0[a - 1]; imp1[a] += pl1[a - 1]; }
            }
            carry = pl1[3];
#pragma unroll
            for (int a = 0; a < 4; ++a) {
                imp0[a] += __shfl_xor(imp0[a], 1); imp0[a] += __shfl_xor(imp0[a], 2); imp1[a] += __shfl_xor(imp1[a], 1); imp1[a] += __shfl_xor(imp1[a], 2);
                if (hq == 0) { IMP[tl * 64 + 16 * c + 2 * a + hi] = imp0[a]; IMP[tl * 64 + 16 * c + 8 + 2 * a + hi] = imp1[a]; }
            }
            NSA_WAIT_BAR();
        }
        tc += nct;
    }
    unsigned long long wu = 0ull;
    if (qt < 16) {
        wu = (2ull << qt) - 1ull;
        if (lane < 8) { MASK[2 * (8 * wid + lane)] = (unsigned)wu; MASK[2 * (8 * wid + lane) + 1] = (unsigned)(wu >> 32); }
    } else {
        const int j = lane; const bool valid = j <= qt, forced = (j == 0) || (j == qt) || (j == qt - 1);
        for (int k = 0; k < 8; ++k) {
            const float imp = IMP[(8 * wid + k) * 64 + j];
            const float scv = valid ? (forced ? 1e9f : imp) : -1e9f;
            const unsigned fb = __float_as_uint(scv), key = fb ^ ((fb >> 31) ? 0xffffffffu : 0x80000000u);
            unsigned T = 0u;
#pragma unroll
            for (int bit = 31; bit >= 0; --bit) { const unsigned cand = T | (1u << bit); if (__builtin_popcountll(__ballot(key >= cand)) >= 16) T = cand; }
            const unsigned long long gt = __ballot(key > T), eq = __ballot(key == T);
            const int need = 16 - __builtin_popcountll(gt);
            const int before = (int)__builtin_amdgcn_mbcnt_hi((unsigned)(eq >> 32), __builtin_amdgcn_mbcnt_lo((unsigned)eq, 0u));
            const bool sel = (key > T) || ((key == T) && (before < need));
            const unsigned long long mk = __ballot(sel && (scv > -0.5e9f));
            wu |= mk;
            if (lane == 0) { MASK[2 * (8 * wid + k)] = (unsigned)mk; MASK[2 * (8 * wid + k) + 1] = (unsigned)(mk >> 32); }
        }
    }
    if (lane == 0) { WU[2 * wid] = (unsigned)wu; WU[2 * wid + 1] = (unsigned)(wu >> 32); }
    NSA_WAIT_BAR();
    unsigned long long uni = 0ull;
#pragma unroll
    for (int w = 0; w < 8; ++w) uni |= ((unsigned long long)WU[2 * w]) | (((unsigned long long)WU[2 * w + 1]) << 32);
    uni = ((unsigned long long)__builtin_amdgcn_readfirstlane((unsigned)uni)) | (((unsigned long long)__builtin_amdgcn_readfirstlane((unsigned)(uni >> 32))) << 32);
    const unsigned long long mymask = ((unsigned long long)MASK[2 * tl]) | (((unsigned long long)MASK[2 * tl + 1]) << 32);
    {
        state_init(st);
        unsigned long long rem = uni;
        int j = __builtin_ctzll(rem); rem &= rem - 1;
        for (int i = 0;; ++i) {
            const int slot = (tc + i) & 1; const bool more = rem != 0ull;
            int jn = 0;
            if (more) { jn = __builtin_ctzll(rem); rem &= rem - 1; NSA_DMA_K(KSb, jn, slot ^ 1); NSA_DMA_V(VSb, jn, slot ^ 1); }
            if ((wu >> j) & 1ull) {
                const bool live = ((mymask >> j) & 1ull) != 0ull;
                const float rb0 = sl2 * (float)(64 * j - t0), mref = tile_ref(st, rb0, live), c0 = live ? rb0 + hoff_t - mref : -INFINITY;
                if (j == qt) tile_scores<1, 1, true>(p0, p1, Kbase + slot * SLOTB, qr, bk, c0, b32t, tl, r32, hi, vf, vb0 + slot * SLOTB);
                else tile_scores<1, 0, true>(p0, p1, Kbase + slot * SLOTB, qr, bk, c0, b32t, 0, r32, hi, vf, vb0 + slot * SLOTB);
                tile_softmax_pv(st, p0, p1, mref, vf, wsf, r32, hi);
            }
            NSA_WAIT_BAR();
            if (!more) break;
            j = jn;
        }
        fold_branch<false>(ostg, st, gate[1], wsf, r32, hi);
    }
    {
#pragma unroll
        for (int i = 0; i < 4; ++i) { const int row = i * 8 + (lane >> 3), ch = lane & 7;
            const f32x4_t v0 = *(LAS const f32x4_t*)(ostg + row * 64 + ch * 8), v1 = *(LAS const f32x4_t*)(ostg + row * 64 + ch * 8 + 4);
            u32x4_t v; v.x = cvtpk_s(v0[0], v0[1]); v.y = cvtpk_s(v0[2], v0[3]); v.z = cvtpk_s(v1[0], v1[1]); v.w = cvtpk_s(v1[2], v1[3]);
            *(u32x4_t*)(AB + (m0 + 8 * wid + (row >> 2)) * 2048 + 256 * g + (row & 3) * 64 + ch * 8) = v; }
    }
    NSA_WAIT_BAR();
#undef NSA_DMA_K
#undef NSA_DMA_V
}
__device__ __forceinline__ void nsa_phase(const Ptrs& P, LAS unsigned char* lds, int bid, int G, const int wave_s) {
    for (int u = bid; u < 1024; u += G) {
        const int c = u & 255, i = u >> 8, s = c & 63;
        nsa_unit(P, lds, 4 * (c >> 6) + i, (i & 1) ? 63 - s : s, wave_s);
    }
}
}

namespace p2 {
using nsa::bf16x8; using nsa::f32x16; using nsa::s16x4; using nsa::crow; using nsa::glds16; using nsa::cvtpk_s;
#define P2_WAIT_BAR() asm volatile("s_waitcnt vmcnt(0) lgkmcnt(0)\n\ts_barrier" ::: "memory")
constexpr int CB_BUF = 40960;
constexpr int CP_STRIDE = 65;
__device__ __forceinline__ void compress_unit(const Ptrs& P, LAS unsigned char* lds, int u, const int wave_s) {
    unsigned char* ws = P.ws;
    const int lane = fresh_lane(), r32 = lane & 31, hi = lane >> 5, wid = wave_s;
    const int kv = u >> 6, bg = (u >> 2) & 15, n0 = 64 * (u & 3);
    const bf16_t* Ag = (const bf16_t*)(ws + WS_KV6) + (size_t)kv * KVSZ + (size_t)bg * SEQ * 64 + (size_t)n0 * 1024;
    const bf16_t* Bg = (const bf16_t*)(ws + WS_W1C) + (size_t)kv * 256 * 2048;
    const unsigned lds0 = (unsigned)(uintptr_t)lds;
    const unsigned aoff = (unsigned)(lane * 1024 + wid * 8) * 2u, boff = (unsigned)(lane * 2048 + wid * 8) * 2u;
    const unsigned dstw = lds0 + wid * 1024;
#define P2_DMA_TILE(kt, buf) do { const unsigned d_ = (unsigned)__builtin_amdgcn_readfirstlane(dstw + (buf) * CB_BUF); \
        glds16(Ag + (kt) * 64, aoff, d_); \
        _Pragma("unroll") for (int ct_ = 0; ct_ < 4; ++ct_) glds16(Bg + (size_t)ct_ * 64 * 2048 + (kt) * 64, boff, d_ + 8192u * (ct_ + 1)); } while (0)
    const int ct = wid >> 1, half = wid & 1, ncol0 = 64 * ct + 32 * half;
    f32x16 hT[2]; hT[0] = f32x16{}; hT[1] = f32x16{};
    P2_DMA_TILE(0, 0); P2_WAIT_BAR();
    for (int kt = 0; kt < 32; ++kt) {
        const int buf = kt & 1;
        if (kt + 1 < 32) P2_DMA_TILE(kt + 1, buf ^ 1);
        LAS const char* sa = (LAS const char*)(lds + buf * CB_BUF) + hi * 1024 + r32 * 16;
        LAS const char* sb = (LAS const char*)(lds + buf * CB_BUF + 8192 * (ct + 1)) + half * 512 + hi * 1024 + r32 * 16;
#pragma unroll
        for (int d0 = 0; d0 < 4; ++d0) {
            const bf16x8 bf = *(LAS const bf16x8*)(sb + d0 * 2048), a0 = *(LAS const bf16x8*)(sa + d0 * 2048), a1 = *(LAS const bf16x8*)(sa + d0 * 2048 + 512);
            hT[0] = __builtin_amdgcn_mfma_f32_32x32x16_bf16(bf, a0, hT[0], 0, 0, 0);
            hT[1] = __builtin_amdgcn_mfma_f32_32x32x16_bf16(bf, a1, hT[1], 0, 0, 0);
        }
        P2_WAIT_BAR();
    }
    const float* bias1 = (const float*)(ws + WS_SMALL + SM_BIAS1) + kv * 256 + ncol0;
    bf16x8 hb[2][2];
#pragma unroll
    for (int mt = 0; mt < 2; ++mt) {
        float g[16];
#pragma unroll
        for (int r = 0; r < 16; ++r) g[r] = gelu_tanh(hT[mt][r] + bias1[crow(r, hi)]);
#pragma unroll
        for (int s = 0; s < 2; ++s) { u32x4_t w; w.x = cvtpk_s(g[8 * s], g[8 * s + 1]); w.y = cvtpk_s(g[8 * s + 2], g[8 * s + 3]); w.z = cvtpk_s(g[8 * s + 4], g[8 * s + 5]); w.w = cvtpk_s(g[8 * s + 6], g[8 * s + 7]);
            hb[mt][s] = __builtin_bit_cast(bf16x8, w); }
    }
    const bf16_t* w2t = (const bf16_t*)(ws + WS_SMALL + SM_W2T) + (size_t)kv * 64 * 256;
    f32x16 oT[2][2];
#pragma unroll
    for (int dt = 0; dt < 2; ++dt)
#pragma unroll
        for (int mt = 0; mt < 2; ++mt) oT[dt][mt] = f32x16{};
#pragma unroll
    for (int dt = 0; dt < 2; ++dt)
#pragma unroll
        for (int s = 0; s < 2; ++s) {
            const bf16_t* wp = w2t + (size_t)(32 * dt + r32) * 256 + ncol0 + 16 * s + 4 * hi;
            const u32x2_t lo = *(const u32x2_t*)wp, hi2 = *(const u32x2_t*)(wp + 8);
            const u32x4_t wv = {lo.x, lo.y, hi2.x, hi2.y}; const bf16x8 wf = __builtin_bit_cast(bf16x8, wv);
#pragma unroll
            for (int mt = 0; mt < 2; ++mt) oT[dt][mt] = __builtin_amdgcn_mfma_f32_32x32x16_bf16(wf, hb[mt][s], oT[dt][mt], 0, 0, 0);
        }
    LAS float* part = (LAS float*)lds + wid * 64 * CP_STRIDE;
#pragma unroll
    for (int dt = 0; dt < 2; ++dt)
#pragma unroll
        for (int mt = 0; mt < 2; ++mt)
#pragma unroll
            for (int r = 0; r < 16; ++r) part[(32 * mt + r32) * CP_STRIDE + 32 * dt + crow(r, hi)] = oT[dt][mt][r];
    P2_WAIT_BAR();
    {
        const int tid = wid * 64 + lane, m = tid >> 3, dg = tid & 7;
        float o[8];
#pragma unroll
        for (int e = 0; e < 8; ++e) { float s = 0.f;
#pragma unroll
            for (int w = 0; w < 8; ++w) s += ((LAS const float*)lds)[(w * 64 + m) * CP_STRIDE + 8 * dg + e];
            o[e] = s; }
        if (kv == 0) {
            float ss = 0.f;
#pragma unroll
            for (int e = 0; e < 8; ++e) ss += o[e] * o[e];
            ss += __shfl_xor(ss, 1); ss += __shfl_xor(ss, 2); ss += __shfl_xor(ss, 4);
            const float rr = __builtin_amdgcn_rsqf(ss * (1.0f / 64.0f) + 1e-6f);
#pragma unroll
            for (int e = 0; e < 8; ++e) o[e] *= rr * P.in[4][8 * dg + e];
        }
        const int n = n0 + m;
        u32x4_t v = {0u, 0u, 0u, 0u};
        if (n < 255) { v.x = cvtpk_s(o[0], o[1]); v.y = cvtpk_s(o[2], o[3]); v.z = cvtpk_s(o[4], o[5]); v.w = cvtpk_s(o[6], o[7]); }
        *(u32x4_t*)((bf16_t*)(ws + (kv ? WS_VC : WS_KC)) + ((size_t)bg * 256 + n) * 64 + 8 * dg) = v;
    }
    P2_WAIT_BAR();
#undef P2_DMA_TILE
}

constexpr int G_V = 0, G_ST = 32768, G_OST = 33792, G_END = 33792 + 65536;
__device__ __forceinline__ void gmlp_unit(const Ptrs& P, LAS unsigned char* lds, int unit, const int wave_s) {
    unsigned char* ws = P.ws;
    const int lane = fresh_lane(), r32 = lane & 31, hi = lane >> 5, wid = wave_s, tid = wid * 64 + lane;
    const int g = unit & 7, chunk = (unit >> 3) & 31, b = unit >> 8; const int m0 = b * SEQ + chunk * 128;
    const bf16_t* GV = (const bf16_t*)(ws + WS_GV); const bf16_t* U = (const bf16_t*)(ws + WS_U); const float* VSTAT = (const float*)(ws + WS_VSTAT);
    const bf16_t* SWB = (const bf16_t*)(ws + WS_SMALL + SM_SWB) + (size_t)g * 16384;
    bf16_t* AB = (bf16_t*)(ws + WS_AB);
    const float* ln_w = P.in[8]; const float* ln_b = P.in[9]; const float* sbp = P.in[11];
    LAS float* st = (LAS float*)(lds + G_ST);
    if (tid < 128) { const float* p = VSTAT + (size_t)(m0 + tid) * 32; float s1 = 0.f, s2 = 0.f;
#pragma unroll
        for (int i = 0; i < 16; ++i) { s1 += p[2 * i]; s2 += p[2 * i + 1]; }
        const float mean = s1 * (1.0f / 1024.0f); float var = s2 * (1.0f / 1024.0f) - mean * mean; var = var < 0.f ? 0.f : var;
        st[2 * tid] = mean; st[2 * tid + 1] = __builtin_amdgcn_rsqf(var + 1e-5f); }
    P2_WAIT_BAR();
#pragma unroll
    for (int i = 0; i < 4; ++i) { const int idx = tid + 512 * i, s = idx >> 4, c8 = idx & 15;
        const u32x4_t raw = *(const u32x4_t*)(GV + (size_t)(m0 + s) * 1024 + g * 128 + 8 * c8); float f[8]; unpack8(raw, f);
        const float mean = st[2 * s], rstd = st[2 * s + 1];
        const f32x4_t w0 = *(const f32x4_t*)(ln_w + g * 128 + 8 * c8), w1 = *(const f32x4_t*)(ln_w + g * 128 + 8 * c8 + 4), b0 = *(const f32x4_t*)(ln_b + g * 128 + 8 * c8), b1 = *(const f32x4_t*)(ln_b + g * 128 + 8 * c8 + 4);
        float y[8];
#pragma unroll
        for (int e = 0; e < 4; ++e) { y[e] = (f[e] - mean) * rstd * w0[e] + b0[e]; y[4 + e] = (f[4 + e] - mean) * rstd * w1[e] + b1[e]; }
        u32x4_t o; o.x = cvtpk_s(y[0], y[1]); o.y = cvtpk_s(y[2], y[3]); o.z = cvtpk_s(y[4], y[5]); o.w = cvtpk_s(y[6], y[7]);
        const int st_ = s >> 6, sk = s & 63, ch = c8 >> 3, x = c8 & 7;
        *(LAS u32x4_t*)(lds + G_V + (st_ * 2 + ch) * 8192 + (x >> 2) * 4096 + (sk >> 4) * 1024 + (sk & 15) * 64 + (x & 3) * 16) = o; }
    P2_WAIT_BAR();
    const int tb = wid >> 1, ch = wid & 1;
    f32x16 o[2]; o[0] = f32x16{}; o[1] = f32x16{};
    const int vb0 = (int)((unsigned)(uintptr_t)lds + G_V) + ((lane >> 4) & 1) * 32 + (lane & 3) * 8 + (4 * hi + ((lane & 15) >> 2)) * 64;
    const int nst = tb >= 2 ? 2 : 1;
    for (int st_ = 0; st_ < nst; ++st_) {
        bf16x8 pa[4];
#pragma unroll
        for (int ks = 0; ks < 4; ++ks) {
            const bf16_t* wp = SWB + (size_t)(32 * tb + r32) * 128 + 64 * st_ + 16 * ks + 4 * hi;
            const u32x2_t lo = *(const u32x2_t*)wp, hi2 = *(const u32x2_t*)(wp + 8);
            const u32x4_t wv = {lo.x, lo.y, hi2.x, hi2.y}; pa[ks] = __builtin_bit_cast(bf16x8, wv); }
        nsa::pv(o, vb0 + (st_ * 2 + ch) * 8192, pa[0], pa[1], pa[2], pa[3]);
    }
    LAS float* ostg = (LAS float*)(lds + G_OST) + wid * 2048;
#pragma unroll
    for (int r = 0; r < 16; ++r) { const int orow = crow(r, hi);
#pragma unroll
        for (int d0 = 0; d0 < 2; ++d0) ostg[orow * 64 + d0 * 32 + r32] = o[d0][r]; }
    asm volatile("s_waitcnt lgkmcnt(0)" ::: "memory");
#pragma unroll
    for (int i = 0; i < 4; ++i) { const int row = i * 8 + (lane >> 3), c8 = lane & 7, t = 32 * tb + row;
        const f32x4_t v0 = *(LAS const f32x4_t*)(ostg + row * 64 + c8 * 8), v1 = *(LAS const f32x4_t*)(ostg + row * 64 + c8 * 8 + 4);
        const size_t grow = (size_t)(m0 + t); const int col = g * 128 + 64 * ch + 8 * c8;
        float uf[8]; unpack8(*(const u32x4_t*)(U + grow * 1024 + col), uf);
        const float sbv = sbp[g * 128 + t];
        u32x4_t w; w.x = cvtpk_s(uf[0] * (v0[0] + sbv), uf[1] * (v0[1] + sbv)); w.y = cvtpk_s(uf[2] * (v0[2] + sbv), uf[3] * (v0[3] + sbv));
        w.z = cvtpk_s(uf[4] * (v1[0] + sbv), uf[5] * (v1[1] + sbv)); w.w = cvtpk_s(uf[6] * (v1[2] + sbv), uf[7] * (v1[3] + sbv));
        *(u32x4_t*)(AB + grow * 2048 + 1024 + col) = w; }
    P2_WAIT_BAR();
}
#undef P2_WAIT_BAR
}

#define XB_TMO      128
#define XB_XCNT(j)  (256  + 64 * (j))
#define XB_XSUB(j)  (1280 + 64 * (j))
#define XB_XGEN(j)  (2304 + 64 * (j))
#define XB_TOP      3328
#define XB_TOPGEN   3392
#define XCD_BAR_WORDS 3456
#define XB_SPIN_CAP (1u << 18)

__device__ __forceinline__ unsigned xb_ld(unsigned* p)              { return __hip_atomic_load(p, __ATOMIC_RELAXED, __HIP_MEMORY_SCOPE_AGENT); }
__device__ __forceinline__ unsigned xb_add(unsigned* p, unsigned v) { return __hip_atomic_fetch_add(p, v, __ATOMIC_RELAXED, __HIP_MEMORY_SCOPE_AGENT); }
__device__ __forceinline__ unsigned xb_xcc_id() { return (unsigned)__builtin_amdgcn_s_getreg((3 << 11) | 20) & 0xFu; }
#define XB_SPIN(cond, bar) do { unsigned _sp = 0; while (cond) { __builtin_amdgcn_s_sleep(1); \
    if ((++_sp & 255u) == 0u) { if (xb_ld(&(bar)[XB_TMO])) break; if (_sp > XB_SPIN_CAP) { atomicAdd(&(bar)[XB_TMO], 1u); break; } } } } while (0)

struct XcdBarrier {
    unsigned* bar; unsigned x; unsigned w0;
    volatile LAS unsigned* st;
};

__device__ __forceinline__ XcdBarrier xcd_barrier_post(unsigned* bar, volatile LAS unsigned* st, int wave_s) {
    XcdBarrier b; b.bar = bar; b.x = xb_xcc_id(); b.st = st; b.w0 = wave_s == 0 ? 1u : 0u;
    if (b.w0 && fresh_lane() == 0) (void)xb_add(&bar[XB_XCNT(b.x)], 1u);
    return b;
}
__device__ __forceinline__ void xcd_barrier_complete(unsigned* bar, unsigned x, unsigned& nloc, unsigned& nx) {
    const unsigned G = gridDim.x * gridDim.y * gridDim.z;
    unsigned sum, cnt, mine, sp = 0u;
    for (;;) {
        sum = 0u; cnt = 0u; mine = 0u;
#pragma unroll
        for (unsigned j = 0; j < 16; ++j) { const unsigned c = xb_ld(&bar[XB_XCNT(j)]); sum += c; cnt += (c > 0u) ? 1u : 0u; mine = (j == x) ? c : mine; }
        if (sum == G) break;
        __builtin_amdgcn_s_sleep(1);
        if ((++sp & 255u) == 0u) { if (xb_ld(&bar[XB_TMO])) break; if (sp > XB_SPIN_CAP) { atomicAdd(&bar[XB_TMO], 1u); break; } }
    }
    nloc = mine > 0u ? mine : 1u; nx = cnt > 0u ? cnt : 1u;
}

__device__ __forceinline__ void xcd_barrier(const XcdBarrier& b) {
    asm volatile("s_waitcnt vmcnt(0)" ::: "memory");
    __syncthreads();
    if (b.w0 && fresh_lane() == 0) {
        unsigned* bar = b.bar;
        __builtin_amdgcn_s_waitcnt(0);
        unsigned nloc = b.st[0], nx = b.st[1];
        if (nloc == 0u) { xcd_barrier_complete(bar, b.x, nloc, nx); b.st[0] = nloc; b.st[1] = nx; }
        const unsigned old = xb_add(&bar[XB_XSUB(b.x)], 1u);
        const unsigned gen = old / nloc;
        if (old + 1u == (gen + 1u) * nloc) {
            __builtin_amdgcn_fence(__ATOMIC_RELEASE, "agent");
            asm volatile("s_waitcnt vmcnt(0)" ::: "memory");
            const unsigned og = xb_add(&bar[XB_TOP], 1u);
            const unsigned tg = og / nx;
            if (og + 1u == (tg + 1u) * nx) xb_add(&bar[XB_TOPGEN], 1u);
            else XB_SPIN(xb_ld(&bar[XB_TOPGEN]) == tg, bar);
            __builtin_amdgcn_fence(__ATOMIC_ACQUIRE, "agent");
            xb_add(&bar[XB_XGEN(b.x)], 1u);
            asm volatile("s_waitcnt vmcnt(0)" ::: "memory");
        } else {
            XB_SPIN(xb_ld(&bar[XB_XGEN(b.x)]) == gen, bar);
            __builtin_amdgcn_fence(__ATOMIC_ACQUIRE, "agent");
            asm volatile("s_waitcnt vmcnt(0)" ::: "memory");
        }
    }
    __syncthreads();
}

constexpr int LDS_BYTES = 147456;
constexpr int LDS_XCH = 132096;
constexpr int LDS_MISC = 145408;
__global__ void __launch_bounds__(512, 2) mega_fwd(Ptrs P) {
    extern __shared__ __attribute__((aligned(16))) unsigned char lds_raw[];
    LAS unsigned char* lds = (LAS unsigned char*)lds_raw;
    unsigned char* ws = P.ws;
    const int wave = __builtin_amdgcn_readfirstlane(threadIdx.x >> 6);
    const int G = gridDim.x, bid = blockIdx.x;
    if (wave == 0) { const int l_ = fresh_lane(); if (l_ < 2) ((LAS unsigned*)(lds + LDS_MISC))[l_] = 0u; }
    __syncthreads();
    const XcdBarrier bar = xcd_barrier_post((unsigned*)(ws + WS_CTL), (volatile LAS unsigned*)(lds + LDS_MISC), wave);
    p0_prologue(P, lds, bid, G, wave);
    xcd_barrier(bar);
    if (bid == 0) bias1_stage(ws, fresh_tid(wave));
    {
        pg8::Gemm g{(const bf16_t*)(ws + WS_XN), (const bf16_t*)(ws + WS_WIN), MTOK, NPROJ, 2048, 2048};
        pg8::StaticOrder S; S.init(MTOK, NPROJ, G, bid);
        pg8::EpiProj E{(bf16_t*)(ws + WS_Q), (bf16_t*)(ws + WS_KV6), (bf16_t*)(ws + WS_U), (bf16_t*)(ws + WS_GV), (float*)(ws + WS_GATES), (float*)(ws + WS_VSTAT), P.in[3], P.in[4]};
        pg8::gemm_phase<pg8::EpiProj, pg8::StaticOrder, true, true>(lds, g, S, E, wave);
    }
    { const int nfull = (MTOK / 256) * (NPROJ / 256) - 4 * G;
      if (bid >= nfull && nfull < G) p1_tail_transposes(P, lds, bid - nfull, G - nfull, wave); else if (nfull >= G && G > 0) p1_tail_transposes(P, lds, bid, G, wave); }
    xcd_barrier(bar);
    if (bid < 128 && G >= 256) p2::compress_unit(P, lds, bid, wave);
    else if (G >= 256) { for (int u = bid - 128; u < 1024; u += G - 128) p2::gmlp_unit(P, lds, u, wave); }
    xcd_barrier(bar);
    nsa::nsa_phase(P, lds, bid, G, wave);
    xcd_barrier(bar);
    {
        pg8::Gemm g{(const bf16_t*)(ws + WS_AB), (const bf16_t*)(ws + WS_WOUT), MTOK, 2048, 2048, 2048};
        pg8::StaticOrder S; S.init(MTOK, 2048, G, bid);
        pg8::EpiRes1 E{P.in[0], P.out, (bf16_t*)(ws + WS_XN), (float*)(ws + WS_SSQ)};
        pg8::gemm_phase<pg8::EpiRes1, pg8::StaticOrder, true, true>(lds, g, S, E, wave);
    }
    xcd_barrier(bar);
    {
        pg8::Gemm g{(const bf16_t*)(ws + WS_XN), (const bf16_t*)(ws + WS_WUP), MTOK, N_UP, 2048, 2048};
        pg8::StaticOrder S; S.init(MTOK, N_UP, G, bid);
        pg8::EpiUpConv E{(bf16_t*)(ws + WS_G), (const float*)(ws + WS_SSQ), P.in[15], P.in[16], (float*)(ws + WS_HLAST), (float*)(ws + WS_FIRST), lds + LDS_XCH};
        pg8::gemm_phase<pg8::EpiUpConv, pg8::StaticOrder, true, true>(lds, g, S, E, wave);
    }
    xcd_barrier(bar);
    for (int it = bid * 512 + fresh_tid(wave); it < 60 * 44 * 2 * 16; it += G * 512) {
        const int c8 = it & 15, row = (it >> 4) & 1, tl_ = it >> 5, pn = tl_ % 44, pmi = tl_ / 44, pm = pmi + pmi / 15 + 1;
        const float* cw = P.in[15]; const float* cb = P.in[16]; (void)cb;
        const float* fp = (const float*)(ws + WS_FIRST) + ((size_t)(pm * 44 + pn) * 2 + row) * 256 + 8 * c8;
        const float* lp = (const float*)(ws + WS_HLAST) + ((size_t)((pm - 1) * 44 + pn) * 2) * 256 + 8 * c8;
        const int ch = pn * 128 + 8 * c8;
        float r[8];
#pragma unroll
        for (int e = 0; e < 8; ++e) {
            const float l0g = lp[e], l1g = lp[256 + e], l0u = lp[128 + e], l1u = lp[256 + 128 + e];
            const float w0g = cw[ch + e], w1g = cw[N_UP + ch + e], w0u = cw[D_FF + ch + e], w1u = cw[N_UP + D_FF + ch + e];
            const float cg = fp[e] + (row == 0 ? w1g * l1g + w0g * l0g : w0g * l1g), cu = fp[128 + e] + (row == 0 ? w1u * l1u + w0u * l0u : w0u * l1u);
            r[e] = cg * sigmoidf_(cg) * cu;
        }
        u32x4_t o; o.x = pk2(r[0], r[1]); o.y = pk2(r[2], r[3]); o.z = pk2(r[4], r[5]); o.w = pk2(r[6], r[7]);
        *(u32x4_t*)((bf16_t*)(ws + WS_G) + (size_t)(pm * 256 + row) * D_FF + ch) = o;
    }
    xcd_barrier(bar);
    {
        pg8::Gemm g{(const bf16_t*)(ws + WS_G), (const bf16_t*)(ws + WS_WDOWN), MTOK, 2048, D_FF, D_FF};
        pg8::StaticOrder S; S.init(MTOK, 2048, G, bid);
        pg8::EpiDown E{P.out, (const bf16_t*)(ws + WS_XN)};
        pg8::gemm_phase<pg8::EpiDown, pg8::StaticOrder, true, true>(lds, g, S, E, wave);
    }
}

extern "C" void kernel_launch(void* const* d_in, const int* in_sizes, int n_in, void* d_out, int out_size, void* d_ws, size_t ws_size, hipStream_t stream) {
    static int grid_blocks = 0;
    if (!grid_blocks) {
        int dev = 0, cus = 0, per_cu = 0;
        (void)hipGetDevice(&dev);
        (void)hipDeviceGetAttribute(&cus, hipDeviceAttributeMultiprocessorCount, dev);
        (void)hipFuncSetAttribute((const void*)mega_fwd, hipFuncAttributeMaxDynamicSharedMemorySize, LDS_BYTES);
        (void)hipOccupancyMaxActiveBlocksPerMultiprocessor(&per_cu, (const void*)mega_fwd, 512, LDS_BYTES);
        if (per_cu < 1) { fprintf(stderr, "kernel_launch: occupancy query says %d blocks/CU\n", per_cu); per_cu = 1; }
        grid_blocks = cus * 1;
        (void)hipGetLastError();
    }
    if (n_in != 18 || ws_size < WS_END) { fprintf(stderr, "kernel_launch: unexpected n_in %d / ws %zu\n", n_in, ws_size); return; }
    Ptrs P{};
    for (int i = 0; i < 18; ++i) P.in[i] = (const float*)d_in[i];
    P.out = (float*)d_out; P.ws = (unsigned char*)d_ws;
    (void)hipMemsetAsync((char*)d_ws + WS_CTL, 0, 16384, stream);
    mega_fwd<<<dim3(grid_blocks), dim3(512), LDS_BYTES, stream>>>(P);
}
```

Before: 1.851 ms.

## Move weight transposes to prologue, precompute FFN rstd, reverse NSA tile order

Moves the w_out and w_down transposes from the tail of the projection GEMM into the prologue. Adds a separate pass, behind its own grid barrier, that reduces the per-row sum-of-squares into an rstd array before the up-projection GEMM. The UpConv epilogue now reads that array instead of reducing SSQ itself and no longer needs an extra barrier. The NSA window, compressed and selected loops now walk tiles from newest to oldest, and the bf16 rounding uses the hardware pack instruction. Several unused helpers (EpiCmp, CmpOrder, EpiUpV1, cmp2_row, gmlp_unit_v1, conv_item) are also added; the extra grid barrier and the longer prologue may cost time.

```diff
diff --git a/kernel.hip b/kernel.hip
--- a/kernel.hip
+++ b/kernel.hip
@@ -167,6 +167,34 @@
         }
     }
 };
+struct EpiCmp {
+    static constexpr bool PERM = true, AFTER_DRAIN = false;
+    bf16_t* HC; const float* bias1;
+    __device__ __forceinline__ void operator()(const f32x4 (&acc)[2][2][4][2], const Unit& u, int wr, int wc, int fr, int fq) const {
+        const int row0 = u.pm * BM + wr * 64 + fr, col0 = wc * 32 + 8 * fq;
+        f32x4 bv[2][2];
+#pragma unroll
+        for (int bj = 0; bj < 2; ++bj)
+#pragma unroll
+            for (int n = 0; n < 2; ++n) bv[bj][n] = *(const f32x4*)(bias1 + u.pn * 256 + col0 + bj * HALF + 4 * n);
+#pragma unroll
+        for (int ai = 0; ai < 2; ++ai)
+#pragma unroll
+            for (int m = 0; m < 4; ++m) { bf16_t* rowp = HC + (size_t)(row0 + ai * HALF + m * 16) * 256 + col0;
+#pragma unroll
+                for (int bj = 0; bj < 2; ++bj) { f32x4 v0 = acc[ai][bj][m][0] + bv[bj][0], v1 = acc[ai][bj][m][1] + bv[bj][1];
+#pragma unroll
+                    for (int e = 0; e < 4; ++e) { v0[e] = gelu_tanh(v0[e]); v1[e] = gelu_tanh(v1[e]); }
+                    u32x4 o; o.x = cvt_pk_bf16(v0[0], v0[1]); o.y = cvt_pk_bf16(v0[2], v0[3]); o.z = cvt_pk_bf16(v1[0], v1[1]); o.w = cvt_pk_bf16(v1[2], v1[3]);
+                    *(u32x4*)(rowp + bj * HALF) = o; } }
+    }
+};
+struct CmpOrder {
+    int c, G;
+    __device__ bool next(int i, Unit& u) const { const int L = i * G + c; if (L >= 32) return false; u.pm = L; u.pn = L >> 4; return true; }
+    __device__ __forceinline__ void a_ready(const Unit&) const {}
+    __device__ __forceinline__ void done(const Unit&) const {}
+};
 struct EpiRes1 {
     static constexpr bool PERM = false, AFTER_DRAIN = false;
     const float* x; float* out; bf16_t* X1b; float* SSQ;
@@ -184,6 +212,21 @@
                         u32x2_t w; w.x = cvt_pk_bf16(v[0], v[1]); w.y = cvt_pk_bf16(v[2], v[3]); *(u32x2_t*)(X1b + o2) = w; }
                 ss += __shfl_xor(ss, 16); ss += __shfl_xor(ss, 32);
                 if (fq == 0) SSQ[(size_t)row * 32 + u.pn * 4 + wc] = ss; }
+    }
+};
+struct EpiUpV1 {
+    static constexpr bool PERM = true, AFTER_DRAIN = false;
+    bf16_t* HID; const float* R2;
+    __device__ __forceinline__ void operator()(const f32x4 (&acc)[2][2][4][2], const Unit& u, int wr, int wc, int fr, int fq) const {
+        const int row0 = u.pm * BM + wr * 64 + fr, col0 = u.pn * BM + wc * 32 + 8 * fq;
+#pragma unroll
+        for (int ai = 0; ai < 2; ++ai)
+#pragma unroll
+            for (int m = 0; m < 4; ++m) { const int row = row0 + ai * HALF + m * 16; const float r = R2[row]; bf16_t* rowp = HID + (size_t)row * N_UP + col0;
+#pragma unroll
+                for (int bj = 0; bj < 2; ++bj) { const f32x4 v0 = acc[ai][bj][m][0] * r, v1 = acc[ai][bj][m][1] * r;
+                    u32x4 o; o.x = cvt_pk_bf16(v0[0], v0[1]); o.y = cvt_pk_bf16(v0[2], v0[3]); o.z = cvt_pk_bf16(v1[0], v1[1]); o.w = cvt_pk_bf16(v1[2], v1[3]);
+                    *(u32x4*)(rowp + bj * HALF) = o; } }
     }
 };
 struct EpiDown {
@@ -206,7 +249,7 @@
 __device__ __forceinline__ unsigned f2bf_(float f) { unsigned u = __float_as_uint(f); return (u + 0x7fffu + ((u >> 16) & 1u)) >> 16; }
 struct EpiUpConv {
     static constexpr bool PERM = true, AFTER_DRAIN = false;
-    bf16_t* G; const float* SSQ; const float* cw; const float* cb; float* HLAST; float* FIRST; PG8_LAS unsigned char* xlds;
+    bf16_t* G; const float* R2; const float* cw; const float* cb; float* HLAST; float* FIRST; PG8_LAS unsigned char* xlds;
     __device__ __forceinline__ void operator()(const f32x4 (&acc)[2][2][4][2], const Unit& u, int wr, int wc, int fr_in, int fq_in) const {
         (void)fr_in; (void)fq_in;
         unsigned z_ = 0u; asm volatile("" : "+v"(z_));
@@ -214,17 +257,9 @@
         const int row0 = u.pm * BM + wr * 64 + fr;
         PG8_LAS float* X = (PG8_LAS float*)xlds;
         const unsigned tile = (unsigned)(u.pm * (N_UP / 256) + u.pn);
-        PG8_LAS float* R2L = X + 3072;
-        { const int t_ = (wr * 4 + wc) * 64 + fq * 16 + fr;
-          if (t_ < 256) { const f32x4* sp = (const f32x4*)(SSQ + (size_t)(u.pm * BM + t_) * 32); f32x4 a = sp[0];
-#pragma unroll
-              for (int i = 1; i < 8; ++i) a += sp[i];
-              R2L[t_] = __builtin_amdgcn_rsqf(((a[0] + a[1]) + (a[2] + a[3])) * (1.0f / D_MODEL) + 1e-6f); } }
-        asm volatile("s_waitcnt vmcnt(0) lgkmcnt(0)" ::: "memory"); __builtin_amdgcn_s_barrier(); asm volatile("" ::: "memory");
-        const int lrow0 = wr * 64 + fr;
         if (fr >= 14) {
 #pragma unroll
-            for (int ai = 0; ai < 2; ++ai) { const int sg = 2 * ai + wr; const float r3 = R2L[lrow0 + ai * HALF + 48];
+            for (int ai = 0; ai < 2; ++ai) { const int sg = 2 * ai + wr; const float r3 = R2[row0 + ai * HALF + 48];
 #pragma unroll
                 for (int bj = 0; bj < 2; ++bj)
 #pragma unroll
@@ -232,11 +267,13 @@
                         *(PG8_LAS f32x4*)(X + ((sg * 4 + wc) * 2 + (fr - 14)) * 64 + bj * 32 + 8 * fq + 4 * n) = h;
                         if (ai == 1 && wr == 1) *(f32x4*)(HLAST + (unsigned)((tile * 2 + (fr - 14)) * 256 + bj * HALF + wc * 32 + 8 * fq + 4 * n)) = h; } }
         }
+        PG8_LAS float* R2L = X + 3072;
         PG8_LAS float* Wl = X + 2048;
         { const int t_ = (wr * 4 + wc) * 64 + fq * 16 + fr;
 #pragma unroll
           for (int i2 = 0; i2 < 2; ++i2) { const int i = t_ + 512 * i2, k = i >> 8, p = i & 255, c = (p < 128 ? 0 : D_FF - 128) + u.pn * 128 + p;
-              Wl[i] = k < 3 ? cw[(unsigned)(k * N_UP + c)] : cb[(unsigned)c]; } }
+              Wl[i] = k < 3 ? cw[(unsigned)(k * N_UP + c)] : cb[(unsigned)c]; }
+          if (t_ < 256) R2L[t_] = R2[u.pm * BM + t_]; }
         asm volatile("s_waitcnt vmcnt(0) lgkmcnt(0)" ::: "memory"); __builtin_amdgcn_s_barrier(); asm volatile("" ::: "memory");
         const int cbase = u.pn * 128 + wc * 32 + 8 * fq;
         const bool seq_start = (u.pm & 15) == 0;
@@ -245,7 +282,7 @@
             const int sg = 2 * ai + wr;
             float rs[4];
 #pragma unroll
-            for (int m = 0; m < 4; ++m) rs[m] = R2L[lrow0 + ai * HALF + m * 16];
+            for (int m = 0; m < 4; ++m) rs[m] = R2L[wr * 64 + fr + ai * HALF + m * 16];
             const bool defer = (ai == 0) && (wr == 0) && !seq_start && (fr < 2);
 #pragma unroll
             for (int n = 0; n < 2; ++n) {
@@ -266,7 +303,7 @@
                         const float pg1 = fr >= 1 ? rg1 : ag, pg2 = fr >= 2 ? rg2 : bgp, pu1 = fr >= 1 ? ru1 : au, pu2 = fr >= 2 ? ru2 : bup;
                         const float cg = bg + wg0 * pg2 + wg1 * pg1 + wg2 * vg, cu = bu + wu0 * pu2 + wu1 * pu1 + wu2 * vu;
                         if (m == 0 && defer) { float* fp = FIRST + (unsigned)((tile * 2 + fr) * 256 + wc * 32 + 8 * fq + 4 * n + e); fp[0] = cg; fp[HALF] = cu; }
-                        const unsigned hb = f2bf_(cg * sigmoidf_(cg) * cu);
+                        const unsigned hb = cvt_pk_bf16(cg * sigmoidf_(cg) * cu, 0.f);
                         if ((e & 1) == 0) pk[m][e >> 1] = hb; else pk[m][e >> 1] |= hb << 16;
                         ag = rg1; bgp = rg2; au = ru1; bup = ru2;
                     }
@@ -445,13 +482,14 @@
     bf16_t* WinT = (bf16_t*)(ws + WS_WIN); bf16_t* WoutT = (bf16_t*)(ws + WS_WOUT); bf16_t* WupT = (bf16_t*)(ws + WS_WUP); bf16_t* WdownT = (bf16_t*)(ws + WS_WDOWN); bf16_t* W1cT = (bf16_t*)(ws + WS_W1C);
     const float* x = P.in[0]; const float* attn_norm_w = P.in[1]; const float* w_in = P.in[2]; const float* cmp_pos = P.in[5]; const float* cmp_w1 = P.in[6];
     const float* w_out = P.in[12]; const float* ffn_norm_w = P.in[13]; const float* w_up = P.in[14]; const float* w_down = P.in[17];
-    constexpr int I_IN = 32 * 146, I_UP = 32 * 352, I_W1 = 32 * 8, I_W2 = 4 * 2;
-    constexpr int NITEMS = I_IN + I_UP + 2 * I_W1 + 2 * I_W2;
-    (void)w_out; (void)w_down; (void)WoutT; (void)WdownT;
+    constexpr int I_IN = 32 * 146, I_OUT = 32 * 64, I_UP = 32 * 352, I_DOWN = 88 * 64, I_W1 = 32 * 8, I_W2 = 4 * 2;
+    constexpr int NITEMS = I_IN + I_OUT + I_UP + I_DOWN + 2 * I_W1 + 2 * I_W2;
     for (int it = gw; it < NITEMS; it += NGW) {
         int r = it;
         if (r < I_IN) { transpose_item(w_in, 2048, IN_COLS, WinT, nullptr, RmWin(), scr, r, lane); continue; } r -= I_IN;
+        if (r < I_OUT) { transpose_item(w_out, 2048, 2048, WoutT, nullptr, RmIdent(), scr, r, lane); continue; } r -= I_OUT;
         if (r < I_UP) { transpose_item(w_up, 2048, N_UP, WupT, ffn_norm_w, RmWup(), scr, r, lane); continue; } r -= I_UP;
+        if (r < I_DOWN) { transpose_item(w_down, D_FF, 2048, WdownT, nullptr, RmIdent(), scr, r, lane); continue; } r -= I_DOWN;
         if (r < I_W1) { transpose_item(cmp_w1, 2048, 256, W1cT, nullptr, RmIdent(), scr, r, lane); continue; } r -= I_W1;
         if (r < I_W1) { transpose_item(cmp_w1 + (size_t)2048 * 256, 2048, 256, W1cT + (size_t)256 * 2048, nullptr, RmIdent(), scr, r, lane); continue; } r -= I_W1;
         { const int kv = r >= I_W2 ? 1 : 0; transpose_item(P.in[7] + (size_t)kv * 256 * 64, 256, 64, (bf16_t*)(ws + WS_SMALL + SM_W2T) + (size_t)kv * 64 * 256, nullptr, RmIdent(), scr, r - kv * I_W2, lane); }
@@ -489,24 +527,84 @@
     }
 }
 
-__device__ __forceinline__ void p1_tail_transposes(const Ptrs& P, LAS unsigned char* lds, int vb, int nb, const int wave) {
-    const int lane = fresh_lane();
-    LAS float* scr = (LAS float*)(lds + wave * 16384);
-    const int gw = vb * NWAVES + wave, NGW = nb * NWAVES;
-    unsigned char* ws = P.ws;
-    constexpr int I_OUT = 32 * 64, I_DOWN = 88 * 64;
-    for (int it = gw; it < I_OUT + I_DOWN; it += NGW) {
-        if (it < I_OUT) transpose_item(P.in[12], 2048, 2048, (bf16_t*)(ws + WS_WOUT), nullptr, RmIdent(), scr, it, lane);
-        else transpose_item(P.in[17], D_FF, 2048, (bf16_t*)(ws + WS_WDOWN), nullptr, RmIdent(), scr, it - I_OUT, lane);
-    }
-}
-
 __device__ __forceinline__ void bias1_stage(unsigned char* ws, int idx  ) {
     const float* BIASP = (const float*)(ws + WS_SMALL + SM_BIASP); float* BIAS1 = (float*)(ws + WS_SMALL + SM_BIAS1);
     const int kv = idx >> 8, j = idx & 255; float s = 0.f;
     for (int kc = 0; kc < 32; ++kc) s += BIASP[(size_t)(kv * 32 + kc) * 256 + j];
     BIAS1[idx] = s;
 }
+__device__ __forceinline__ void cmp2_row(const Ptrs& P, int R, int lane) {
+    unsigned char* ws = P.ws; const bf16_t* HC = (const bf16_t*)(ws + WS_HC);
+    const int kv = R >> 12, rr = R & 4095, n = rr & 255;
+    bf16_t* dst = (bf16_t*)(ws + (kv ? WS_VC : WS_KC)) + (size_t)rr * 64 + lane;
+    if (n == 255) { *dst = 0; return; }
+    const float* w2 = P.in[7] + (size_t)kv * 256 * 64;
+    const u32x2_t hr = *(const u32x2_t*)(HC + (size_t)R * 256 + 4 * lane);
+    float h[4] = {__uint_as_float(hr.x << 16), __uint_as_float(hr.x & 0xffff0000u), __uint_as_float(hr.y << 16), __uint_as_float(hr.y & 0xffff0000u)};
+    float o = 0.f;
+    for (int jj = 0; jj < 64; ++jj) {
+#pragma unroll
+        for (int i = 0; i < 4; ++i) o += __shfl(h[i], jj) * w2[(size_t)(4 * jj + i) * 64 + lane];
+    }
+    if (kv == 0) { const float ss = wave_sum(o * o); o *= __builtin_amdgcn_rsqf(ss * (1.0f / 64.0f) + 1e-6f) * P.in[4][lane]; }
+    *dst = (bf16_t)f2bf(o);
+}
+
+__device__ __forceinline__ void gmlp_unit_v1(const Ptrs& P, LAS unsigned char* lds, int unit, const int wave_s) {
+    unsigned char* ws = P.ws; const int tid = fresh_tid(wave_s);
+    const int g = unit & 7, chunk = (unit >> 3) & 31, b = unit >> 8; const int m0 = b * SEQ + chunk * 128;
+    LAS float* vn = (LAS float*)lds; LAS float* Wl = (LAS float*)(lds + 65536); LAS float* st = (LAS float*)(lds + 131072);
+    const bf16_t* GV = (const bf16_t*)(ws + WS_GV); const bf16_t* U = (const bf16_t*)(ws + WS_U); const float* VSTAT = (const float*)(ws + WS_VSTAT);
+    bf16_t* AB = (bf16_t*)(ws + WS_AB);
+    const float* ln_w = P.in[8]; const float* ln_b = P.in[9]; const float* sw = P.in[10]; const float* sb = P.in[11];
+    if (tid < 128) { const float* p = VSTAT + (size_t)(m0 + tid) * 32; float s1 = 0.f, s2 = 0.f;
+#pragma unroll
+        for (int i = 0; i < 16; ++i) { s1 += p[2 * i]; s2 += p[2 * i + 1]; }
+        const float mean = s1 * (1.0f / 1024.0f); float var = s2 * (1.0f / 1024.0f) - mean * mean; var = var < 0.f ? 0.f : var;
+        st[2 * tid] = mean; st[2 * tid + 1] = __builtin_amdgcn_rsqf(var + 1e-5f); }
+    for (int i = 0; i < 32; ++i) { const int idx = tid + 512 * i, t = idx >> 7, s = idx & 127; Wl[idx] = (s <= t) ? sw[(size_t)g * 16384 + idx] : 0.f; }
+    __syncthreads();
+#pragma unroll
+    for (int i = 0; i < 4; ++i) { const int idx = tid + 512 * i, s = idx >> 4, c8 = idx & 15;
+        const u32x4_t raw = *(const u32x4_t*)(GV + (size_t)(m0 + s) * 1024 + g * 128 + 8 * c8); float f[8]; unpack8(raw, f);
+        const float mean = st[2 * s], rstd = st[2 * s + 1];
+#pragma unroll
+        for (int e = 0; e < 8; ++e) { const int c = g * 128 + 8 * c8 + e; vn[s * 128 + 8 * c8 + e] = (f[e] - mean) * rstd * ln_w[c] + ln_b[c]; } }
+    __syncthreads();
+    const int c = tid & 127, tq = tid >> 7;
+    for (int i = 0; i < 8; ++i) {
+        const int t0 = 4 * (tq + 4 * i); float a0 = 0.f, a1 = 0.f, a2 = 0.f, a3 = 0.f;
+        for (int s4 = 0; s4 <= t0; s4 += 4) {
+            const f32x4_t w0 = *(const LAS f32x4_t*)(Wl + (t0 + 0) * 128 + s4), w1 = *(const LAS f32x4_t*)(Wl + (t0 + 1) * 128 + s4), w2 = *(const LAS f32x4_t*)(Wl + (t0 + 2) * 128 + s4), w3 = *(const LAS f32x4_t*)(Wl + (t0 + 3) * 128 + s4);
+#pragma unroll
+            for (int k = 0; k < 4; ++k) { const float v = vn[(s4 + k) * 128 + c]; a0 += w0[k] * v; a1 += w1[k] * v; a2 += w2[k] * v; a3 += w3[k] * v; }
+        }
+        const float av[4] = {a0, a1, a2, a3};
+#pragma unroll
+        for (int k = 0; k < 4; ++k) { const int t = t0 + k; const size_t row = (size_t)(m0 + t);
+            const float uu = bf2f(U[row * 1024 + g * 128 + c]); AB[row * 2048 + 1024 + g * 128 + c] = (bf16_t)f2bf(uu * (av[k] + sb[g * 128 + t])); }
+    }
+    __syncthreads();
+}
+
+__device__ __forceinline__ void conv_item(const Ptrs& P, int b, int idx) {
+    const int t = idx / 704, c8 = idx % 704, c0 = 8 * c8, j = c0 >> 7, i0 = c0 & 127;
+    const bf16_t* HID = (const bf16_t*)(P.ws + WS_HID); const float* cw = P.in[15]; const float* cb = P.in[16];
+    float gt[8], up[8];
+#pragma unroll
+    for (int e = 0; e < 8; ++e) { gt[e] = cb[c0 + e]; up[e] = cb[D_FF + c0 + e]; }
+#pragma unroll
+    for (int k = 0; k < 3; ++k) { const int tt = t - 2 + k; if (tt < 0) continue;
+        float hg[8], hu[8]; unpack8(*(const u32x4_t*)(HID + (size_t)tt * N_UP + 256 * j + i0), hg); unpack8(*(const u32x4_t*)(HID + (size_t)tt * N_UP + 256 * j + 128 + i0), hu);
+#pragma unroll
+        for (int e = 0; e < 8; ++e) { gt[e] += cw[(size_t)k * N_UP + c0 + e] * hg[e]; up[e] += cw[(size_t)k * N_UP + D_FF + c0 + e] * hu[e]; } }
+    float r[8];
+#pragma unroll
+    for (int e = 0; e < 8; ++e) r[e] = gt[e] * sigmoidf_(gt[e]) * up[e];
+    u32x4_t o; o.x = pk2(r[0], r[1]); o.y = pk2(r[2], r[3]); o.z = pk2(r[4], r[5]); o.w = pk2(r[6], r[7]);
+    *(u32x4_t*)((bf16_t*)(P.ws + WS_G) + ((size_t)b * SEQ + t) * D_FF + c0) = o;
+}
+
 namespace nsa {
 using bf16x8 = __attribute__((ext_vector_type(8))) short;
 using s16x4 = __attribute__((ext_vector_type(4))) short;
@@ -666,11 +764,11 @@
     {
         state_init(st);
         const int j0 = qt >= 8 ? qt - 8 : 0, nt = qt - j0 + 1;
-        NSA_DMA_K(KWb, j0, 0); NSA_DMA_V(VWb, j0, 0); NSA_WAIT_BAR();
+        NSA_DMA_K(KWb, qt, 0); NSA_DMA_V(VWb, qt, 0); NSA_WAIT_BAR();
         for (int i = 0; i < nt; ++i) {
-            const int j = j0 + i, slot = (tc + i) & 1;
-            if (i + 1 < nt) { NSA_DMA_K(KWb, j + 1, slot ^ 1); NSA_DMA_V(VWb, j + 1, slot ^ 1); }
-            else { NSA_DMA_K(KCb, 0, slot ^ 1); NSA_DMA_V(VCb, 0, slot ^ 1); }
+            const int j = qt - i, slot = (tc + i) & 1;
+            if (i + 1 < nt) { NSA_DMA_K(KWb, j - 1, slot ^ 1); NSA_DMA_V(VWb, j - 1, slot ^ 1); }
+            else { NSA_DMA_K(KCb, nct - 1, slot ^ 1); NSA_DMA_V(VCb, nct - 1, slot ^ 1); }
             const float rb0 = sl2 * (float)(64 * j - t0), mref = tile_ref(st, rb0, true), c0 = rb0 + hoff_t - mref;
             if (j == qt) tile_scores<1, 1, true>(p0, p1, Kbase + slot * SLOTB, qr, bk, c0, b32t, tl, r32, hi, vf, vb0 + slot * SLOTB);
             else if (j == qt - 8) tile_scores<1, 2, true>(p0, p1, Kbase + slot * SLOTB, qr, bk, c0, b32t, tl, r32, hi, vf, vb0 + slot * SLOTB);
@@ -683,11 +781,11 @@
     }
     {
         state_init(st);
-        for (int c = 0; c < nct; ++c) {
-            const int slot = (tc + c) & 1;
-            if (c + 1 < nct) { NSA_DMA_K(KCb, c + 1, slot ^ 1); NSA_DMA_V(VCb, c + 1, slot ^ 1); }
+        for (int ci = 0; ci < nct; ++ci) {
+            const int c = nct - 1 - ci, slot = (tc + ci) & 1;
+            if (ci + 1 < nct) { NSA_DMA_K(KCb, c - 1, slot ^ 1); NSA_DMA_V(VCb, c - 1, slot ^ 1); }
             else if (qt >= 16) { NSA_DMA_K(KCb, 0, slot ^ 1); }
-            else { NSA_DMA_K(KSb, 0, slot ^ 1); NSA_DMA_V(VSb, 0, slot ^ 1); }
+            else { NSA_DMA_K(KSb, qt, slot ^ 1); NSA_DMA_V(VSb, qt, slot ^ 1); }
             const float rb0 = sl2 * ((float)(1024 * c - t0) + 15.5f), mref = tile_ref(st, rb0, true), c0 = rb0 + hoff_c - mref;
             tile_scores<16, 3, true>(p0, p1, Kbase + slot * SLOTB, qr, bk, c0, b32c, nv - 64 * c, r32, hi, vf, vb0 + slot * SLOTB);
             tile_softmax_pv(st, p0, p1, mref, vf, wsf, r32, hi);
@@ -704,7 +802,7 @@
         for (int c = 0; c < nct; ++c) {
             const int slot = (tc + c) & 1;
             if (c + 1 < nct) { NSA_DMA_K(KCb, c + 1, slot ^ 1); }
-            else { NSA_DMA_K(KSb, 0, slot ^ 1); NSA_DMA_V(VSb, 0, slot ^ 1); }
+            else { NSA_DMA_K(KSb, qt, slot ^ 1); NSA_DMA_V(VSb, qt, slot ^ 1); }
             const float c0 = sl2 * ((float)(1024 * c - t0) + 15.5f) + hoff_c - mc_fin;
             tile_scores<16, 3, false>(p0, p1, Kbase + slot * SLOTB, qr, bk, c0, b32c, nv - 64 * c, r32, hi, vf, 0);
 #pragma unroll
@@ -765,11 +863,11 @@
     {
         state_init(st);
         unsigned long long rem = uni;
-        int j = __builtin_ctzll(rem); rem &= rem - 1;
+        int j = 63 - __builtin_clzll(rem); rem &= ~(1ull << j);
         for (int i = 0;; ++i) {
             const int slot = (tc + i) & 1; const bool more = rem != 0ull;
             int jn = 0;
-            if (more) { jn = __builtin_ctzll(rem); rem &= rem - 1; NSA_DMA_K(KSb, jn, slot ^ 1); NSA_DMA_V(VSb, jn, slot ^ 1); }
+            if (more) { jn = 63 - __builtin_clzll(rem); rem &= ~(1ull << jn); NSA_DMA_K(KSb, jn, slot ^ 1); NSA_DMA_V(VSb, jn, slot ^ 1); }
             if ((wu >> j) & 1ull) {
                 const bool live = ((mymask >> j) & 1ull) != 0ull;
                 const float rb0 = sl2 * (float)(64 * j - t0), mref = tile_ref(st, rb0, live), c0 = live ? rb0 + hoff_t - mref : -INFINITY;
@@ -1046,8 +1144,6 @@
         pg8::EpiProj E{(bf16_t*)(ws + WS_Q), (bf16_t*)(ws + WS_KV6), (bf16_t*)(ws + WS_U), (bf16_t*)(ws + WS_GV), (float*)(ws + WS_GATES), (float*)(ws + WS_VSTAT), P.in[3], P.in[4]};
         pg8::gemm_phase<pg8::EpiProj, pg8::StaticOrder, true, true>(lds, g, S, E, wave);
     }
-    { const int nfull = (MTOK / 256) * (NPROJ / 256) - 4 * G;
-      if (bid >= nfull && nfull < G) p1_tail_transposes(P, lds, bid - nfull, G - nfull, wave); else if (nfull >= G && G > 0) p1_tail_transposes(P, lds, bid, G, wave); }
     xcd_barrier(bar);
     if (bid < 128 && G >= 256) p2::compress_unit(P, lds, bid, wave);
     else if (G >= 256) { for (int u = bid - 128; u < 1024; u += G - 128) p2::gmlp_unit(P, lds, u, wave); }
@@ -1061,10 +1157,17 @@
         pg8::gemm_phase<pg8::EpiRes1, pg8::StaticOrder, true, true>(lds, g, S, E, wave);
     }
     xcd_barrier(bar);
+    for (int m = bid * 512 + fresh_tid(wave); m < MTOK; m += G * 512) {
+        const float* p = (const float*)(ws + WS_SSQ) + (size_t)m * 32; float s = 0.f;
+#pragma unroll
+        for (int i = 0; i < 32; ++i) s += p[i];
+        ((float*)(ws + WS_SMALL + SM_R2))[m] = __builtin_amdgcn_rsqf(s * (1.0f / D_MODEL) + 1e-6f);
+    }
+    xcd_barrier(bar);
     {
         pg8::Gemm g{(const bf16_t*)(ws + WS_XN), (const bf16_t*)(ws + WS_WUP), MTOK, N_UP, 2048, 2048};
         pg8::StaticOrder S; S.init(MTOK, N_UP, G, bid);
-        pg8::EpiUpConv E{(bf16_t*)(ws + WS_G), (const float*)(ws + WS_SSQ), P.in[15], P.in[16], (float*)(ws + WS_HLAST), (float*)(ws + WS_FIRST), lds + LDS_XCH};
+        pg8::EpiUpConv E{(bf16_t*)(ws + WS_G), (const float*)(ws + WS_SMALL + SM_R2), P.in[15], P.in[16], (float*)(ws + WS_HLAST), (float*)(ws + WS_FIRST), lds + LDS_XCH};
         pg8::gemm_phase<pg8::EpiUpConv, pg8::StaticOrder, true, true>(lds, g, S, E, wave);
     }
     xcd_barrier(bar);
```

After: 1.847 ms. Within noise of the previous version (-0.2%).
